# Kernel optimization log

Hardware: AMD Instinct MI355X
Metric: run time of the kernel (lower is better)

Reference implementation:

```python
"""Hybrid bidirectional encoder block with parallel head groups (Hymba-style).

One layer:
  h  = RMSNorm(x)
  z  = h @ W_in                       -> [q | k | v | u] column partition
  ya = 2-D neighbourhood attention(q, k, v)   (16 heads x 64, QK-norm, 2-D rel-pos bias)
  ys = bidirectional S5 (u)           (64 channel groups x 16, 64-dim complex state per group) + GELU + GLU
  x  = x + concat(RMSNorm(ya), RMSNorm(ys)) @ W_out
  x  = x + SwiGLU(RMSNorm(x))

Inputs: x [BATCH, SEQ, D_MODEL] float32 plus per-layer parameters stacked on a leading DEPTH axis.
Output: [BATCH, SEQ, D_MODEL].
"""
import math
import jax, jax.numpy as jnp
from jax import lax

D_MODEL = 2048
BATCH = 4
SEQ = 4096
DEPTH = 1

GRID_W = 64
WIN_H = 8
WIN_W = 16
ATTN_WIDTH = D_MODEL // 2
SSM_WIDTH = D_MODEL - ATTN_WIDTH
MIX_WIDTH = ATTN_WIDTH + SSM_WIDTH
HEAD_DIM = 64
N_HEADS = ATTN_WIDTH // HEAD_DIM
SSM_GROUP_CH = 16
SSM_GROUPS = SSM_WIDTH // SSM_GROUP_CH
SSM_STATE = 64
N_DIRS = 2
D_FF = ((8 * D_MODEL + 3 * 256 - 1) // (3 * 256)) * 256
IN_WIDTH = 3 * ATTN_WIDTH + SSM_WIDTH
RMS_EPS = 1e-6
NEG_INF = -1e30


def rmsnorm(x, g):
    xf = x.astype(jnp.float32)
    y = xf * lax.rsqrt(jnp.mean(xf * xf, axis=-1, keepdims=True) + RMS_EPS)
    return (y * g.astype(jnp.float32)).astype(x.dtype)


def neighbourhood_attention(q, k, v, q_gain, k_gain, rpb):
    """q,k,v: [B, S, H, Dh]; rpb: [H, 2*WIN_H-1, 2*WIN_W-1]. Returns [B, S, H*Dh]."""
    b, s, h, dh = q.shape
    rows = s // GRID_W
    kh = min(WIN_H, rows)
    q = rmsnorm(q, q_gain)
    k = rmsnorm(k, k_gain)
    qg = q.reshape(b, rows, GRID_W, h, dh)
    kg = k.reshape(b, rows, GRID_W, h, dh)
    vg = v.reshape(b, rows, GRID_W, h, dh)
    r_idx = jnp.arange(rows)
    row_start = jnp.clip(r_idx - kh // 2, 0, rows - kh)
    key_rows = row_start[:, None] + jnp.arange(kh)[None, :]
    k_blk = kg[:, key_rows]
    v_blk = vg[:, key_rows]
    c_idx = jnp.arange(GRID_W)
    col_start = jnp.clip(c_idx - WIN_W // 2, 0, GRID_W - WIN_W)
    col_in = (c_idx[None, :] >= col_start[:, None]) & (c_idx[None, :] < col_start[:, None] + WIN_W)
    dr_idx = key_rows - r_idx[:, None] + (WIN_H - 1)
    dc_idx = jnp.clip(c_idx[None, :] - c_idx[:, None], -(WIN_W - 1), WIN_W - 1) + (WIN_W - 1)
    bias = rpb[:, dr_idx[:, None, :, None], dc_idx[None, :, None, :]].astype(jnp.float32)
    scale = 1.0 / math.sqrt(dh)
    scores = jnp.einsum('brqhd,brikhd->bhrqik', qg, k_blk).astype(jnp.float32) * scale
    scores = jnp.where(col_in[None, None, None, :, None, :], scores + bias[None], NEG_INF)
    p = jax.nn.softmax(scores.reshape(b, h, rows, GRID_W, kh * GRID_W), axis=-1)
    p = p.reshape(b, h, rows, GRID_W, kh, GRID_W).astype(v.dtype)
    out = jnp.einsum('bhrqik,brikhd->brqhd', p, v_blk)
    return out.reshape(b, s, h * dh)


def _linear_recurrence(e1, e2):
    a1, b1 = e1
    a2, b2 = e2
    return a2 * a1, a2 * b1 + b2


def s5_bidirectional(u, a_re, a_im, b_re, b_im, c_re, c_im, log_step, d_skip, w_glu, b_glu):
    """u: [B, S, SSM_WIDTH]. a_*: [2, G, P]; b_*: [2, G, P, C]; c_*: [2, G, C, P];
    log_step: [2, G]; d_skip: [SSM_WIDTH]; w_glu: [SSM_WIDTH, SSM_WIDTH]; b_glu: [SSM_WIDTH]."""
    b, s, _ = u.shape
    ug = u.astype(jnp.float32).reshape(b, s, SSM_GROUPS, SSM_GROUP_CH)
    uc = lax.complex(ug, jnp.zeros_like(ug))
    y = jnp.zeros_like(ug)
    for d in range(N_DIRS):
        lam = lax.complex(jnp.minimum(a_re[d].astype(jnp.float32), -1e-4), a_im[d].astype(jnp.float32))
        dt = jnp.exp(log_step[d].astype(jnp.float32))[:, None]
        lam_bar = jnp.exp(lam * dt)
        b_mat = lax.complex(b_re[d].astype(jnp.float32), b_im[d].astype(jnp.float32))
        b_bar = ((lam_bar - 1.0) / lam)[:, :, None] * b_mat
        c_mat = lax.complex(c_re[d].astype(jnp.float32), c_im[d].astype(jnp.float32))
        bu = jnp.einsum('bsgc,gpc->bsgp', uc, b_bar)
        a_seq = jnp.broadcast_to(lam_bar[None, None], (1, s, SSM_GROUPS, SSM_STATE))
        _, states = lax.associative_scan(_linear_recurrence, (a_seq, bu), reverse=(d == 1), axis=1)
        y = y + jnp.real(jnp.einsum('bsgp,gcp->bsgc', states, c_mat))
    y = y.reshape(b, s, SSM_WIDTH) + d_skip.astype(jnp.float32) * ug.reshape(b, s, SSM_WIDTH)
    y = jax.nn.gelu(y.astype(u.dtype))
    return y * jax.nn.sigmoid(y @ w_glu + b_glu)


def setup_inputs(seed: int = 0) -> dict:
    key = jax.random.key(seed)
    ks = jax.random.split(key, 24)
    f32 = jnp.float32
    L, G, P, C = DEPTH, SSM_GROUPS, SSM_STATE, SSM_GROUP_CH
    nrm = lambda k, shp, sc: jax.random.normal(k, shp, f32) * sc
    a_im_base = jnp.pi * jnp.arange(P, dtype=f32)
    return {
        "x": jax.random.normal(ks[0], (BATCH, SEQ, D_MODEL), f32),
        "g_mix": 1.0 + nrm(ks[1], (L, D_MODEL), 0.05),
        "w_in": nrm(ks[2], (L, D_MODEL, IN_WIDTH), D_MODEL ** -0.5),
        "q_gain": 1.0 + nrm(ks[3], (L, HEAD_DIM), 0.05),
        "k_gain": 1.0 + nrm(ks[4], (L, HEAD_DIM), 0.05),
        "rpb": nrm(ks[5], (L, N_HEADS, 2 * WIN_H - 1, 2 * WIN_W - 1), 0.5),
        "ssm_a_re": -0.5 + nrm(ks[6], (L, N_DIRS, G, P), 0.01),
        "ssm_a_im": a_im_base + nrm(ks[7], (L, N_DIRS, G, P), 0.01),
        "ssm_b_re": nrm(ks[8], (L, N_DIRS, G, P, C), (2 * C) ** -0.5),
        "ssm_b_im": nrm(ks[9], (L, N_DIRS, G, P, C), (2 * C) ** -0.5),
        "ssm_c_re": nrm(ks[10], (L, N_DIRS, G, C, P), (2 * P) ** -0.5),
        "ssm_c_im": nrm(ks[11], (L, N_DIRS, G, C, P), (2 * P) ** -0.5),
        "ssm_log_step": jax.random.uniform(ks[12], (L, N_DIRS, G), f32, math.log(1e-3), math.log(1e-1)),
        "ssm_d": nrm(ks[13], (L, SSM_WIDTH), 1.0),
        "w_glu": nrm(ks[14], (L, SSM_WIDTH, SSM_WIDTH), SSM_WIDTH ** -0.5),
        "b_glu": nrm(ks[15], (L, SSM_WIDTH), 0.02),
        "g_out_attn": 1.0 + nrm(ks[16], (L, ATTN_WIDTH), 0.05),
        "g_out_ssm": 1.0 + nrm(ks[17], (L, SSM_WIDTH), 0.05),
        "w_out": nrm(ks[18], (L, MIX_WIDTH, D_MODEL), MIX_WIDTH ** -0.5),
        "g_ffn": 1.0 + nrm(ks[19], (L, D_MODEL), 0.05),
        "w_ffn_gate": nrm(ks[20], (L, D_MODEL, D_FF), D_MODEL ** -0.5),
        "w_ffn_up": nrm(ks[21], (L, D_MODEL, D_FF), D_MODEL ** -0.5),
        "w_ffn_down": nrm(ks[22], (L, D_FF, D_MODEL), D_FF ** -0.5),
    }


def reference(x, g_mix, w_in, q_gain, k_gain, rpb, ssm_a_re, ssm_a_im, ssm_b_re, ssm_b_im,
              ssm_c_re, ssm_c_im, ssm_log_step, ssm_d, w_glu, b_glu, g_out_attn, g_out_ssm,
              w_out, g_ffn, w_ffn_gate, w_ffn_up, w_ffn_down):
    b, s, _ = x.shape
    for l in range(DEPTH):
        h = rmsnorm(x, g_mix[l])
        z = h @ w_in[l]
        q, k, v, u = jnp.split(z, [ATTN_WIDTH, 2 * ATTN_WIDTH, 3 * ATTN_WIDTH], axis=-1)
        q = q.reshape(b, s, N_HEADS, HEAD_DIM)
        k = k.reshape(b, s, N_HEADS, HEAD_DIM)
        v = v.reshape(b, s, N_HEADS, HEAD_DIM)
        ya = neighbourhood_attention(q, k, v, q_gain[l], k_gain[l], rpb[l])
        ys = s5_bidirectional(u, ssm_a_re[l], ssm_a_im[l], ssm_b_re[l], ssm_b_im[l],
                              ssm_c_re[l], ssm_c_im[l], ssm_log_step[l], ssm_d[l],
                              w_glu[l], b_glu[l])
        y = jnp.concatenate([rmsnorm(ya, g_out_attn[l]), rmsnorm(ys, g_out_ssm[l])], axis=-1)
        x = x + y @ w_out[l]
        h = rmsnorm(x, g_ffn[l])
        x = x + (jax.nn.silu(h @ w_ffn_gate[l]) * (h @ w_ffn_up[l])) @ w_ffn_down[l]
    return x
```

## Files before the change

### kernel.hip

```cpp
#include <hip/hip_runtime.h>
#include <cstdio>
#include <cstdint>

#define DUP_PHASE (-1)
#ifndef MK_N_LAUNCHES
#define MK_N_LAUNCHES 1
#endif

#define GAS __attribute__((address_space(1)))
#define LAS __attribute__((address_space(3)))
typedef unsigned short bf16_t;
typedef short bf16x8 __attribute__((ext_vector_type(8)));
typedef short s16x4 __attribute__((ext_vector_type(4)));
typedef float f32x4 __attribute__((ext_vector_type(4)));
typedef float f32x2 __attribute__((ext_vector_type(2)));
typedef unsigned u32x4 __attribute__((ext_vector_type(4)));
typedef unsigned u32x2 __attribute__((ext_vector_type(2)));

constexpr int BATCH = 4, SEQ = 4096, DM = 2048, M = BATCH * SEQ;
constexpr int AW = 1024, SW = 1024, NH = 16, HD = 64, NQKV = 3 * AW, INW = 4096, DFF = 5632;
constexpr int GRIDW = 64, NROWS = SEQ / GRIDW;
constexpr int SG = 64, SC = 16, SP = 64;
constexpr int CL = 32, NCH = SEQ / CL, RCH = M / CL;
constexpr int KS5 = CL * SC + 256;
constexpr float RMS_EPS = 1e-6f;
constexpr int NPHASE = 7;

constexpr size_t MiB = 1u << 20;
constexpr size_t WS_CTL = 0, CTL_ZERO_BYTES = 65536;
constexpr size_t WS_WIN = 1 * MiB, WS_WGLU = 17 * MiB, WS_WOUT = 19 * MiB, WS_WGU = 27 * MiB, WS_WD = 71 * MiB;
constexpr size_t WS_WST = 93 * MiB, WS_TW = 109 * MiB, WS_LAML = 157 * MiB;
constexpr size_t WS_XN = 158 * MiB;
constexpr size_t WS_BIG = 222 * MiB;
constexpr size_t WS_A5 = WS_BIG + 96 * MiB, WS_E = WS_BIG + 144 * MiB;
constexpr size_t WS_YAYS = 398 * MiB, WS_SSQ = 462 * MiB, WS_END = 464 * MiB;
constexpr size_t WS_SSQA16 = WS_SSQ, WS_SSQA = WS_SSQ + 1 * MiB, WS_SSQS4 = WS_SSQA + 65536, WS_SSQX8 = WS_SSQS4 + 4 * 65536;
constexpr int CW_BAR = 4096;
static_assert((size_t)(CW_BAR + 3456) * 4 <= CTL_ZERO_BYTES, "ctl");

constexpr int RING_BYTES = 131072;
constexpr int MISC_OFF = 143360;
constexpr int LDS_BYTES = 147456;

__device__ __forceinline__ unsigned cvt_pk_bf16(float lo, float hi) { unsigned r; asm volatile("v_cvt_pk_bf16_f32 %0, %1, %2" : "=v"(r) : "v"(lo), "v"(hi)); return r; }
__device__ __forceinline__ float bf_lo(unsigned w) { return __uint_as_float(w << 16); }
__device__ __forceinline__ float bf_hi(unsigned w) { return __uint_as_float(w & 0xffff0000u); }
__device__ __forceinline__ float fast_rcp(float x) { return __builtin_amdgcn_rcpf(x); }
__device__ __forceinline__ float fast_exp2(float x) { return __builtin_amdgcn_exp2f(x); }
__device__ __forceinline__ float sigmoidf_(float x) { return fast_rcp(1.0f + fast_exp2(-1.44269504089f * x)); }
__device__ __forceinline__ float gelu_tanh(float x) { const float t = x * (1.0f + 0.044715f * x * x); return x * fast_rcp(1.0f + fast_exp2(-2.30220818f * t)); }
__device__ __forceinline__ float wave_sum(float v) {
#pragma unroll
    for (int o = 1; o < 64; o <<= 1) v += __shfl_xor(v, o);
    return v;
}

namespace pg8 {
constexpr int BM = 256, BK = 64, HALF = 128, HTB = HALF * BK * 2, NXCD = 8, WGM = 8;
__host__ __device__ __forceinline__ int lds_byte(int r, int c) { const int st = (r >> 4) * 2 + (c >> 5), rr = r & 15, cc = c & 31, ob = rr * 64 + cc * 2; return st * 1024 + (ob ^ (((ob >> 9) & 1) << 5)); }
__host__ __device__ __forceinline__ void stage_rc(int b, int& R, int& C) { const int st = b / 1024, sb = b % 1024, swz = sb ^ (((sb >> 9) & 1) << 5); R = (st >> 1) * 16 + swz / 64; C = (st & 1) * 32 + (swz % 64) / 2; }
__host__ __device__ __forceinline__ int perm32(int rho) { const int n = rho >> 4, i = rho & 15; return 8 * (i >> 2) + 4 * n + (i & 3); }

struct Unit { int pm, pn, g, kh; };
struct Gemm { const bf16_t* A; const bf16_t* Bt; int lda, ldb, K; size_t sA, sB; };

struct StaticOrder {
    int nM, nN, nwg, G, c;
    __device__ void init(int M_, int N_, int G_, int c_) { nM = M_ / BM; nN = N_ / BM; nwg = nM * nN; G = G_; c = c_; }
    __device__ bool next(int i, Unit& u) const {
        const long L = (long)i * G + c; if (L >= nwg) return false;
        int wgid = (int)L; { const int q = nwg / NXCD, r = nwg % NXCD, xcd = wgid % NXCD, off = wgid / NXCD; wgid = (xcd < r ? xcd * (q + 1) : r * (q + 1) + (xcd - r) * q) + off; }
        const int nig = WGM * nN, gid = wgid / nig, fm = gid * WGM, gsz = (nM - fm) < WGM ? (nM - fm) : WGM;
        u.pm = fm + ((wgid % nig) % gsz); u.pn = (wgid % nig) / gsz; u.g = 0; u.kh = 0; return true;
    }
};
struct SplitKOrder {
    StaticOrder so;
    __device__ bool next(int i, Unit& u) const { if (!so.next(i >> 1, u)) return false; u.kh = i & 1; return true; }
};
struct ListOrder {
    int n; Unit u0, u1;
    __device__ bool next(int i, Unit& u) const { if (i >= n) return false; u = i == 0 ? u0 : u1; return true; }
};
struct BatchOrder {
    int nM, nN, nwg, G, c;
    __device__ void init(int nM_, int nN_, int nb, int G_, int c_) { nM = nM_; nN = nN_; nwg = nM * nN * nb; G = G_; c = c_; }
    __device__ bool next(int i, Unit& u) const {
        const long L = (long)i * G + c; if (L >= nwg) return false;
        const int l = (int)L; u.pn = l % nN; u.pm = (l / nN) % nM; u.g = (l / (nN * nM)) % SG; u.kh = 0; return true;
    }
};

template <class Epi, class Sched>
__device__ __forceinline__ void gemm_phase(LAS unsigned char* lds, const Gemm g, const Sched& S, const Epi& E) {
    int tid = threadIdx.x; asm volatile("" : "+v"(tid));
    const int wid = __builtin_amdgcn_readfirstlane(tid >> 6), lane = tid & 63, wr = wid >> 2, wc = wid & 3, fr = lane & 15, fq = lane >> 4;
    const int K = g.K, nt = K / BK;
    unsigned voffA[2], voffB[2];
#pragma unroll
    for (int i = 0; i < 2; ++i) { int R, C; stage_rc(tid * 16 + i * 8192, R, C); const int Rb = Epi::PERM ? ((R & ~31) + perm32(R & 31)) : R;
        voffA[i] = (unsigned)(R * g.lda + C) * 2u; voffB[i] = (unsigned)(Rb * g.ldb + C) * 2u; }
    const size_t kstep = (size_t)(BK * 2);
    const size_t hstepA = (size_t)HALF * g.lda * 2, hstepB = (size_t)HALF * g.ldb * 2;
    const unsigned ldsw = (unsigned)wid * 1024u;
    const int aoff = lds_byte(wr * 64 + fr, fq * 8), boff = lds_byte(wc * 32 + fr, fq * 8);
#define PG8_SA(b, h) (((b) * 2 + (h)) * HTB)
#define PG8_SB(b, h) ((4 + (b) * 2 + (h)) * HTB)
#define PG8_STAGE(bufoff, gbase, voff) do { _Pragma("unroll") for (int _i = 0; _i < 2; ++_i) \
        __builtin_amdgcn_global_load_lds((const unsigned*)((const char*)(gbase) + (voff)[_i]), (LAS unsigned*)(lds + (bufoff) + ldsw + _i * 8192), 16, 0, 0); } while (0)
#define PG8_LDA(dst, b, h) do { _Pragma("unroll") for (int m = 0; m < 4; ++m) _Pragma("unroll") for (int k = 0; k < 2; ++k) dst[m][k] = *(const LAS bf16x8*)(lds + PG8_SA(b, h) + aoff + m * 2048 + k * 1024); } while (0)
#define PG8_LDB(dst, b, h) do { _Pragma("unroll") for (int n = 0; n < 2; ++n) _Pragma("unroll") for (int k = 0; k < 2; ++k) dst[n][k] = *(const LAS bf16x8*)(lds + PG8_SB(b, h) + boff + n * 2048 + k * 1024); } while (0)
#define PG8_MMA(ai, bj, At, Bt) do { __builtin_amdgcn_s_setprio(1); _Pragma("unroll") for (int m = 0; m < 4; ++m) _Pragma("unroll") for (int n = 0; n < 2; ++n) _Pragma("unroll") for (int k = 0; k < 2; ++k) \
        acc[ai][bj][m][n] = __builtin_amdgcn_mfma_f32_16x16x32_bf16(Bt[n][k], At[m][k], acc[ai][bj][m][n], 0, 0, 0); __builtin_amdgcn_s_setprio(0); } while (0)
#define PG8_WAIT_V(n) asm volatile("s_waitcnt vmcnt(" #n ")" ::: "memory")
#define PG8_WAIT_L(n) asm volatile("s_waitcnt lgkmcnt(" #n ")" ::: "memory")
#define PG8_BAR __builtin_amdgcn_s_barrier()
#define PG8_SCHED __builtin_amdgcn_sched_barrier(0)
    Unit cur, nxt; int ui = 0;
    if (!S.next(0, cur)) return;
    f32x4 acc[2][2][4][2];
#pragma unroll
    for (int a = 0; a < 2; ++a)
#pragma unroll
        for (int b = 0; b < 2; ++b)
#pragma unroll
            for (int m = 0; m < 4; ++m)
#pragma unroll
                for (int n = 0; n < 2; ++n) acc[a][b][m][n] = (f32x4){0.f, 0.f, 0.f, 0.f};
    bf16x8 At[4][2], B0[2][2], B1[2][2];
    const char* cA = (const char*)g.A + ((size_t)cur.g * g.sA + (size_t)cur.pm * BM * g.lda + (size_t)cur.kh * K) * 2;
    const char* cB = (const char*)g.Bt + ((size_t)cur.g * g.sB + (size_t)cur.pn * BM * g.ldb + (size_t)cur.kh * K) * 2;
    PG8_STAGE(PG8_SB(0, 0), cB, voffB); PG8_STAGE(PG8_SB(0, 1), cB + hstepB, voffB); PG8_STAGE(PG8_SA(0, 0), cA, voffA); PG8_STAGE(PG8_SA(0, 1), cA + hstepA, voffA);
    if (wr == 1) PG8_BAR;
    PG8_WAIT_V(2); PG8_BAR;
    PG8_STAGE(PG8_SB(1, 0), cB + kstep, voffB); PG8_STAGE(PG8_SA(1, 0), cA + kstep, voffA); PG8_STAGE(PG8_SB(1, 1), cB + hstepB + kstep, voffB);
    PG8_WAIT_V(6); PG8_BAR;
    for (;;) {
        const bool has_next = S.next(ui + 1, nxt);
        const char* nA = has_next ? (const char*)g.A + ((size_t)nxt.g * g.sA + (size_t)nxt.pm * BM * g.lda + (size_t)nxt.kh * K) * 2 : cA;
        const char* nB = has_next ? (const char*)g.Bt + ((size_t)nxt.g * g.sB + (size_t)nxt.pn * BM * g.ldb + (size_t)nxt.kh * K) * 2 : cB;
        for (int t = 0; t < nt; t += 2) {
            const bool last = (t == nt - 2);
            const char* a1 = cA + (size_t)(t + 1) * kstep;
            const char* a2 = last ? nA : cA + (size_t)(t + 2) * kstep; const char* b2 = last ? nB : cB + (size_t)(t + 2) * kstep;
            const char* a3 = a2 + kstep; const char* b3 = b2 + kstep;
            PG8_LDB(B0, 0, 0); PG8_LDB(B1, 0, 1); PG8_SCHED; PG8_LDA(At, 0, 0); PG8_STAGE(PG8_SA(1, 1), a1 + hstepA, voffA);
            PG8_WAIT_V(8); PG8_WAIT_L(0); PG8_BAR; PG8_MMA(0, 0, At, B0); PG8_MMA(0, 1, At, B1); PG8_BAR; PG8_SCHED;
            PG8_LDA(At, 0, 1); PG8_STAGE(PG8_SB(0, 0), b2, voffB); PG8_STAGE(PG8_SB(0, 1), b2 + hstepB, voffB); PG8_STAGE(PG8_SA(0, 0), a2, voffA);
            PG8_WAIT_V(8); PG8_WAIT_L(0); PG8_BAR; PG8_MMA(1, 0, At, B0); PG8_MMA(1, 1, At, B1); PG8_BAR; PG8_SCHED;
            PG8_LDB(B0, 1, 0); PG8_LDB(B1, 1, 1); PG8_SCHED; PG8_LDA(At, 1, 0); PG8_STAGE(PG8_SA(0, 1), a2 + hstepA, voffA);
            PG8_WAIT_V(8); PG8_WAIT_L(0); PG8_BAR; PG8_MMA(0, 0, At, B0); PG8_MMA(0, 1, At, B1); PG8_BAR; PG8_SCHED;
            PG8_LDA(At, 1, 1); PG8_STAGE(PG8_SB(1, 0), b3, voffB); PG8_STAGE(PG8_SB(1, 1), b3 + hstepB, voffB); PG8_STAGE(PG8_SA(1, 0), a3, voffA);
            PG8_WAIT_V(8); PG8_WAIT_L(0); PG8_BAR; PG8_MMA(1, 0, At, B0); PG8_MMA(1, 1, At, B1); PG8_BAR; PG8_SCHED;
        }
        if (wr == 0) PG8_BAR;
        E(acc, cur, wr, wc, fr, fq);
        if (!has_next) break;
        if (!(Epi::KSPLIT && cur.kh == 0)) {
#pragma unroll
        for (int a = 0; a < 2; ++a)
#pragma unroll
            for (int b = 0; b < 2; ++b)
#pragma unroll
                for (int m = 0; m < 4; ++m)
#pragma unroll
                    for (int n = 0; n < 2; ++n) acc[a][b][m][n] = (f32x4){0.f, 0.f, 0.f, 0.f};
        }
        cur = nxt; cA = nA; cB = nB; ++ui;
        if (wr == 1) PG8_BAR;
    }
    PG8_WAIT_V(0);
    PG8_BAR;
#undef PG8_SA
#undef PG8_SB
#undef PG8_STAGE
#undef PG8_LDA
#undef PG8_LDB
#undef PG8_MMA
#undef PG8_WAIT_V
#undef PG8_WAIT_L
#undef PG8_BAR
#undef PG8_SCHED
}

__device__ __forceinline__ u32x4 pack8(const f32x4 a, const f32x4 b) { u32x4 w; w.x = cvt_pk_bf16(a[0], a[1]); w.y = cvt_pk_bf16(a[2], a[3]); w.z = cvt_pk_bf16(b[0], b[1]); w.w = cvt_pk_bf16(b[2], b[3]); return w; }

struct EpiZ {
    static constexpr bool PERM = true, KSPLIT = false;
    bf16_t* QKV; bf16_t* A5; const float* qg; const float* kg; LAS float* X;
    __device__ __forceinline__ void operator()(f32x4 (&acc)[2][2][4][2], const Unit& u, int wr, int wc, int fr, int fq) const {
        if (u.pn < 8) {
#pragma unroll
            for (int ai = 0; ai < 2; ++ai)
#pragma unroll
                for (int m = 0; m < 4; ++m)
#pragma unroll
                    for (int bj = 0; bj < 2; ++bj) { const f32x4 a0 = acc[ai][bj][m][0], a1 = acc[ai][bj][m][1];
                        float ss = (a0[0] * a0[0] + a0[1] * a0[1]) + (a0[2] * a0[2] + a0[3] * a0[3]) + (a1[0] * a1[0] + a1[1] * a1[1]) + (a1[2] * a1[2] + a1[3] * a1[3]);
                        ss += __shfl_xor(ss, 16); ss += __shfl_xor(ss, 32);
                        if (fq == 0) X[(ai * HALF + wr * 64 + m * 16 + fr) * 8 + bj * 4 + wc] = ss; }
            asm volatile("s_waitcnt lgkmcnt(0)" ::: "memory"); __builtin_amdgcn_s_barrier(); asm volatile("" ::: "memory");
            const float* gp = (u.pn < 4 ? qg : kg) + ((wc & 1) * 32 + 8 * fq); const float gs = u.pn < 4 ? 0.125f * 1.44269504089f : 1.0f;
            const f32x4 g0 = *(const f32x4*)gp * gs, g1 = *(const f32x4*)(gp + 4) * gs;
#pragma unroll
            for (int ai = 0; ai < 2; ++ai)
#pragma unroll
                for (int m = 0; m < 4; ++m) { const int rl = ai * HALF + wr * 64 + m * 16 + fr, row = u.pm * BM + rl;
#pragma unroll
                    for (int bj = 0; bj < 2; ++bj) { const f32x2 pr = *(const LAS f32x2*)(X + rl * 8 + bj * 4 + (wc & 2)); const float rn = __builtin_amdgcn_rsqf((pr.x + pr.y) * (1.0f / HD) + RMS_EPS);
                        const int c8 = u.pn * BM + bj * HALF + wc * 32 + 8 * fq;
                        *(u32x4*)(QKV + (size_t)row * NQKV + c8) = pack8(acc[ai][bj][m][0] * g0 * rn, acc[ai][bj][m][1] * g1 * rn); } }
            return;
        }
#pragma unroll
        for (int ai = 0; ai < 2; ++ai)
#pragma unroll
            for (int m = 0; m < 4; ++m) { const int row = u.pm * BM + ai * HALF + wr * 64 + m * 16 + fr;
#pragma unroll
                for (int bj = 0; bj < 2; ++bj) { const int c8 = u.pn * BM + bj * HALF + wc * 32 + 8 * fq; const u32x4 w = pack8(acc[ai][bj][m][0], acc[ai][bj][m][1]);
                    if (u.pn < 12) *(u32x4*)(QKV + (size_t)row * NQKV + c8) = w;
                    else { const int ch = c8 - NQKV, gg = ch >> 4, c0 = ch & 15, R = row >> 5, s = row & 31; *(u32x4*)(A5 + ((size_t)gg * RCH + R) * KS5 + s * SC + c0) = w; } } }
    }
};
struct EpiE {
    static constexpr bool PERM = false, KSPLIT = false;
    float* E;
    __device__ __forceinline__ void operator()(f32x4 (&acc)[2][2][4][2], const Unit& u, int wr, int wc, int fr, int fq) const {
#pragma unroll
        for (int ai = 0; ai < 2; ++ai)
#pragma unroll
            for (int m = 0; m < 4; ++m) { const int R = u.pm * BM + ai * HALF + wr * 64 + m * 16 + fr; float* rowp = E + ((size_t)u.g * RCH + R) * 256 + wc * 32 + 4 * fq;
#pragma unroll
                for (int bj = 0; bj < 2; ++bj)
#pragma unroll
                    for (int n = 0; n < 2; ++n) *(f32x4*)(rowp + bj * HALF + n * 16) = acc[ai][bj][m][n]; }
    }
};
struct EpiS5Out {
    static constexpr bool PERM = true, KSPLIT = false;
    bf16_t* Yg;
    __device__ __forceinline__ void operator()(f32x4 (&acc)[2][2][4][2], const Unit& u, int wr, int wc, int fr, int fq) const {
#pragma unroll
        for (int ai = 0; ai < 2; ++ai)
#pragma unroll
            for (int m = 0; m < 4; ++m) { const int R = u.pm * BM + ai * HALF + wr * 64 + m * 16 + fr;
#pragma unroll
                for (int bj = 0; bj < 2; ++bj) { const int n8 = u.pn * BM + bj * HALF + wc * 32 + 8 * fq, s = n8 >> 4, c0 = n8 & 15;
                    f32x4 v0 = acc[ai][bj][m][0], v1 = acc[ai][bj][m][1];
#pragma unroll
                    for (int e = 0; e < 4; ++e) { v0[e] = gelu_tanh(v0[e]); v1[e] = gelu_tanh(v1[e]); }
                    *(u32x4*)(Yg + (size_t)(R * CL + s) * SW + u.g * SC + c0) = pack8(v0, v1); } }
    }
};
struct EpiGlu {
    static constexpr bool PERM = true, KSPLIT = false;
    const bf16_t* Yg; const float* bias; bf16_t* YAYS; float* ssq4; LAS float* X;
    __device__ __forceinline__ void operator()(f32x4 (&acc)[2][2][4][2], const Unit& u, int wr, int wc, int fr, int fq) const {
        const int c8b = u.pn * BM + wc * 32 + 8 * fq;
        f32x4 bv[2][2];
#pragma unroll
        for (int bj = 0; bj < 2; ++bj)
#pragma unroll
            for (int n = 0; n < 2; ++n) bv[bj][n] = *(const f32x4*)(bias + c8b + bj * HALF + 4 * n);
#pragma unroll
        for (int ai = 0; ai < 2; ++ai) {
            u32x4 yv[4][2];
#pragma unroll
            for (int m = 0; m < 4; ++m)
#pragma unroll
                for (int bj = 0; bj < 2; ++bj) yv[m][bj] = *(const u32x4*)(Yg + (size_t)(u.pm * BM + ai * HALF + wr * 64 + m * 16 + fr) * SW + c8b + bj * HALF);
#pragma unroll
            for (int m = 0; m < 4; ++m) { const int row = u.pm * BM + ai * HALF + wr * 64 + m * 16 + fr; float ss = 0.f;
#pragma unroll
                for (int bj = 0; bj < 2; ++bj) { const int c8 = c8b + bj * HALF; const u32x4 y = yv[m][bj];
                    const f32x4 a0 = acc[ai][bj][m][0] + bv[bj][0], a1 = acc[ai][bj][m][1] + bv[bj][1];
                    f32x4 v0, v1;
                    v0[0] = bf_lo(y.x) * sigmoidf_(a0[0]); v0[1] = bf_hi(y.x) * sigmoidf_(a0[1]); v0[2] = bf_lo(y.y) * sigmoidf_(a0[2]); v0[3] = bf_hi(y.y) * sigmoidf_(a0[3]);
                    v1[0] = bf_lo(y.z) * sigmoidf_(a1[0]); v1[1] = bf_hi(y.z) * sigmoidf_(a1[1]); v1[2] = bf_lo(y.w) * sigmoidf_(a1[2]); v1[3] = bf_hi(y.w) * sigmoidf_(a1[3]);
#pragma unroll
                    for (int e = 0; e < 4; ++e) ss += v0[e] * v0[e] + v1[e] * v1[e];
                    *(u32x4*)(YAYS + (size_t)row * DM + AW + c8) = pack8(v0, v1); }
                ss += __shfl_xor(ss, 16); ss += __shfl_xor(ss, 32);
                if (fq == 0) X[(ai * HALF + wr * 64 + m * 16 + fr) * 4 + wc] = ss; }
            asm volatile("" ::: "memory"); }
        asm volatile("s_waitcnt lgkmcnt(0)" ::: "memory"); __builtin_amdgcn_s_barrier(); asm volatile("" ::: "memory");
        if (wc == 0 && fq == 0) {
#pragma unroll
            for (int ai = 0; ai < 2; ++ai)
#pragma unroll
                for (int m = 0; m < 4; ++m) { const int rl = ai * HALF + wr * 64 + m * 16 + fr; const f32x4 p = *(const LAS f32x4*)(X + rl * 4);
                    ssq4[(size_t)u.pn * M + u.pm * BM + rl] = (p[0] + p[1]) + (p[2] + p[3]); } }
    }
};
struct EpiRes1 {
    static constexpr bool PERM = true, KSPLIT = true;
    const float* x; bf16_t* XB; const float* ssqa; const float* ssqs4; float* ssqx8; LAS float* X;
    __device__ __forceinline__ void operator()(f32x4 (&acc)[2][2][4][2], const Unit& u, int wr, int wc, int fr, int fq) const {
        if (u.kh == 0) {
#pragma unroll
        for (int ai = 0; ai < 2; ++ai)
#pragma unroll
            for (int m = 0; m < 4; ++m) { const int row = u.pm * BM + ai * HALF + wr * 64 + m * 16 + fr;
                const float sq = (ssqs4[row] + ssqs4[M + row]) + (ssqs4[2 * M + row] + ssqs4[3 * M + row]);
                const float ra = __builtin_amdgcn_rsqf(ssqa[row] * (1.0f / AW) + RMS_EPS), rs = __builtin_amdgcn_rsqf(sq * (1.0f / SW) + RMS_EPS), f = ra * fast_rcp(rs);
#pragma unroll
                for (int bj = 0; bj < 2; ++bj)
#pragma unroll
                    for (int n = 0; n < 2; ++n) acc[ai][bj][m][n] *= f; }
        return; }
        float rsv[2][4];
#pragma unroll
        for (int ai = 0; ai < 2; ++ai)
#pragma unroll
            for (int m = 0; m < 4; ++m) { const int row = u.pm * BM + ai * HALF + wr * 64 + m * 16 + fr;
                const float sq = (ssqs4[row] + ssqs4[M + row]) + (ssqs4[2 * M + row] + ssqs4[3 * M + row]); rsv[ai][m] = __builtin_amdgcn_rsqf(sq * (1.0f / SW) + RMS_EPS); }
#pragma unroll
        for (int am = 0; am < 4; ++am) { const int ai = am >> 1, mb = (am & 1) * 2;
            f32x4 xv[2][2][2];
#pragma unroll
            for (int mm = 0; mm < 2; ++mm)
#pragma unroll
                for (int bj = 0; bj < 2; ++bj) { const float* xp = x + (size_t)(u.pm * BM + ai * HALF + wr * 64 + (mb + mm) * 16 + fr) * DM + u.pn * BM + bj * HALF + wc * 32 + 8 * fq; xv[mm][bj][0] = *(const f32x4*)xp; xv[mm][bj][1] = *(const f32x4*)(xp + 4); }
#pragma unroll
            for (int mm = 0; mm < 2; ++mm) { const int m = mb + mm; const int row = u.pm * BM + ai * HALF + wr * 64 + m * 16 + fr; float ss = 0.f; const float rs = rsv[ai][m];
#pragma unroll
                for (int bj = 0; bj < 2; ++bj) { const size_t off = (size_t)row * DM + u.pn * BM + bj * HALF + wc * 32 + 8 * fq;
                    const f32x4 v0 = xv[mm][bj][0] + acc[ai][bj][m][0] * rs, v1 = xv[mm][bj][1] + acc[ai][bj][m][1] * rs;
#pragma unroll
                    for (int e = 0; e < 4; ++e) ss += v0[e] * v0[e] + v1[e] * v1[e];
                    *(u32x4*)(XB + off) = pack8(v0, v1); }
                ss += __shfl_xor(ss, 16); ss += __shfl_xor(ss, 32);
                if (fq == 0) X[(ai * HALF + wr * 64 + m * 16 + fr) * 4 + wc] = ss; }
            asm volatile("" ::: "memory"); }
        asm volatile("s_waitcnt lgkmcnt(0)" ::: "memory"); __builtin_amdgcn_s_barrier(); asm volatile("" ::: "memory");
        if (wc == 0 && fq == 0) {
#pragma unroll
            for (int ai = 0; ai < 2; ++ai)
#pragma unroll
                for (int m = 0; m < 4; ++m) { const int rl = ai * HALF + wr * 64 + m * 16 + fr; const f32x4 p = *(const LAS f32x4*)(X + rl * 4);
                    ssqx8[(size_t)u.pn * M + u.pm * BM + rl] = (p[0] + p[1]) + (p[2] + p[3]); } }
    }
};
struct EpiSwiGLU {
    static constexpr bool PERM = true, KSPLIT = false;
    bf16_t* H; const float* ssqx8;
    __device__ __forceinline__ void operator()(f32x4 (&acc)[2][2][4][2], const Unit& u, int wr, int wc, int fr, int fq) const {
        float rsv[2][4];
#pragma unroll
        for (int ai = 0; ai < 2; ++ai)
#pragma unroll
            for (int m = 0; m < 4; ++m) { const int row = u.pm * BM + ai * HALF + wr * 64 + m * 16 + fr; float sq = 0.f;
#pragma unroll
                for (int t = 0; t < 8; ++t) sq += ssqx8[(size_t)t * M + row];
                rsv[ai][m] = __builtin_amdgcn_rsqf(sq * (1.0f / DM) + RMS_EPS); }
#pragma unroll
        for (int ai = 0; ai < 2; ++ai)
#pragma unroll
            for (int m = 0; m < 4; ++m) { const int row = u.pm * BM + ai * HALF + wr * 64 + m * 16 + fr; const float rs = rsv[ai][m];
                f32x4 h0, h1;
#pragma unroll
                for (int e = 0; e < 4; ++e) { const float g0 = acc[ai][0][m][0][e] * rs, u0 = acc[ai][1][m][0][e] * rs, g1 = acc[ai][0][m][1][e] * rs, u1 = acc[ai][1][m][1][e] * rs;
                    h0[e] = g0 * sigmoidf_(g0) * u0; h1[e] = g1 * sigmoidf_(g1) * u1; }
                *(u32x4*)(H + (size_t)row * DFF + u.pn * HALF + wc * 32 + 8 * fq) = pack8(h0, h1); }
    }
};
struct EpiRes2 {
    static constexpr bool PERM = true, KSPLIT = false;
    float* out; const bf16_t* XB;
    __device__ __forceinline__ void operator()(f32x4 (&acc)[2][2][4][2], const Unit& u, int wr, int wc, int fr, int fq) const {
#pragma unroll
        for (int ai = 0; ai < 2; ++ai) {
            u32x4 xb[4][2];
#pragma unroll
            for (int m = 0; m < 4; ++m)
#pragma unroll
                for (int bj = 0; bj < 2; ++bj) xb[m][bj] = *(const u32x4*)(XB + (size_t)(u.pm * BM + ai * HALF + wr * 64 + m * 16 + fr) * DM + u.pn * BM + wc * 32 + 8 * fq + bj * HALF);
#pragma unroll
            for (int m = 0; m < 4; ++m) { const size_t roff = (size_t)(u.pm * BM + ai * HALF + wr * 64 + m * 16 + fr) * DM + u.pn * BM + wc * 32 + 8 * fq;
#pragma unroll
                for (int bj = 0; bj < 2; ++bj) { const size_t off = roff + bj * HALF; const u32x4 x4 = xb[m][bj];
                    f32x4 v0, v1; v0[0] = bf_lo(x4.x); v0[1] = bf_hi(x4.x); v0[2] = bf_lo(x4.y); v0[3] = bf_hi(x4.y); v1[0] = bf_lo(x4.z); v1[1] = bf_hi(x4.z); v1[2] = bf_lo(x4.w); v1[3] = bf_hi(x4.w);
                    *(f32x4*)(out + off) = v0 + acc[ai][bj][m][0]; *(f32x4*)(out + off + 4) = v1 + acc[ai][bj][m][1]; } }
            asm volatile("" ::: "memory"); }
    }
};
}

#define RLX_AGENT __ATOMIC_RELAXED, __HIP_MEMORY_SCOPE_AGENT
#define XB_TMO      128
#define XB_XCNT(j)  (256  + 64 * (j))
#define XB_XSUB(j)  (1280 + 64 * (j))
#define XB_XGEN(j)  (2304 + 64 * (j))
#define XB_TOP      3328
#define XB_TOPGEN   3392
#define XCD_BAR_WORDS 3456
#define XB_SPIN_CAP (1u << 24)
__device__ __forceinline__ unsigned xb_ld(unsigned* p)              { return __hip_atomic_load(p, __ATOMIC_RELAXED, __HIP_MEMORY_SCOPE_AGENT); }
__device__ __forceinline__ unsigned xb_add(unsigned* p, unsigned v) { return __hip_atomic_fetch_add(p, v, __ATOMIC_RELAXED, __HIP_MEMORY_SCOPE_AGENT); }
__device__ __forceinline__ unsigned xb_xcc_id() { return (unsigned)__builtin_amdgcn_s_getreg((3 << 11) | 20) & 0xFu; }
#define XB_SPIN(cond, bar) do { unsigned _sp = 0; while (cond) { __builtin_amdgcn_s_sleep(1); \
    if ((++_sp & 255u) == 0u) { if (xb_ld(&(bar)[XB_TMO])) break; if (_sp > XB_SPIN_CAP) { atomicAdd(&(bar)[XB_TMO], 1u); break; } } } } while (0)
struct XcdBarrier { unsigned* bar; unsigned x; volatile LAS unsigned* st; };
__device__ __forceinline__ XcdBarrier xcd_barrier_post(unsigned* bar, volatile LAS unsigned* st) {
    XcdBarrier b; b.bar = bar; b.x = xb_xcc_id(); b.st = st;
    if (threadIdx.x == 0) (void)xb_add(&bar[XB_XCNT(b.x)], 1u);
    return b;
}
__device__ __forceinline__ void xcd_barrier_complete(unsigned* bar, unsigned x, unsigned& nloc, unsigned& nx) {
    const unsigned G = gridDim.x * gridDim.y * gridDim.z;
    unsigned sum, cnt, mine, sp = 0u;
    for (;;) {
        sum = 0u; cnt = 0u; mine = 0u;
#pragma unroll
        for (unsigned j = 0; j < 16; ++j) { const unsigned c = xb_ld(&bar[XB_XCNT(j)]); sum += c; cnt += (c > 0u) ? 1u : 0u; mine = (j == x) ? c : mine; }
        if (sum == G) break;
        __builtin_amdgcn_s_sleep(1);
        if ((++sp & 255u) == 0u) { if (xb_ld(&bar[XB_TMO])) break; if (sp > XB_SPIN_CAP) { atomicAdd(&bar[XB_TMO], 1u); break; } }
    }
    nloc = mine > 0u ? mine : 1u; nx = cnt > 0u ? cnt : 1u;
}
__device__ __forceinline__ void xcd_barrier(const XcdBarrier& b) {
    asm volatile("s_waitcnt vmcnt(0)" ::: "memory");
    __syncthreads();
    if (threadIdx.x == 0) {
        unsigned* bar = b.bar;
        __builtin_amdgcn_s_waitcnt(0);
        unsigned nloc = b.st[0], nx = b.st[1];
        if (nloc == 0u) { xcd_barrier_complete(bar, b.x, nloc, nx); b.st[0] = nloc; b.st[1] = nx; }
        const unsigned old = xb_add(&bar[XB_XSUB(b.x)], 1u);
        const unsigned gen = old / nloc;
        if (old + 1u == (gen + 1u) * nloc) {
            __builtin_amdgcn_fence(__ATOMIC_RELEASE, "agent");
            asm volatile("s_waitcnt vmcnt(0)" ::: "memory");
            const unsigned og = xb_add(&bar[XB_TOP], 1u);
            const unsigned tg = og / nx;
            if (og + 1u == (tg + 1u) * nx) xb_add(&bar[XB_TOPGEN], 1u);
            else XB_SPIN(xb_ld(&bar[XB_TOPGEN]) == tg, bar);
            __builtin_amdgcn_fence(__ATOMIC_ACQUIRE, "agent");
            xb_add(&bar[XB_XGEN(b.x)], 1u);
            asm volatile("s_waitcnt vmcnt(0)" ::: "memory");
        } else {
            XB_SPIN(xb_ld(&bar[XB_XGEN(b.x)]) == gen, bar);
            __builtin_amdgcn_fence(__ATOMIC_ACQUIRE, "agent");
            asm volatile("s_waitcnt vmcnt(0)" ::: "memory");
        }
    }
    __syncthreads();
}

struct Args { const float* in[23]; float* out; unsigned char* ws; int ph_lo, ph_hi, li, dup; };
enum { I_X = 0, I_GMIX, I_WIN, I_QG, I_KG, I_RPB, I_ARE, I_AIM, I_BRE, I_BIM, I_CRE, I_CIM, I_LS, I_D, I_WGLU, I_BGLU, I_GOA, I_GOS, I_WOUT, I_GFFN, I_WG, I_WU, I_WD };

#define LDS_WAIT() asm volatile("s_waitcnt lgkmcnt(0)" ::: "memory")

__device__ __forceinline__ void p0_transpose_item(const float* W, int N, const float* kscale, bf16_t* WT, int ldd, int drow0, int k0, int n0, int lane) {
    const int c = lane >> 3, n4 = (lane & 7) * 4;
    const float* src = W + (size_t)(k0 + 8 * c) * N + n0 + n4;
    f32x4 v[2][8];
#pragma unroll
    for (int h = 0; h < 2; ++h)
#pragma unroll
        for (int i = 0; i < 8; ++i) v[h][i] = __builtin_nontemporal_load((const f32x4*)(src + (size_t)i * N + 32 * h));
    if (kscale) { const f32x4 s0 = *(const f32x4*)(kscale + k0 + 8 * c), s1 = *(const f32x4*)(kscale + k0 + 8 * c + 4);
#pragma unroll
        for (int h = 0; h < 2; ++h)
#pragma unroll
            for (int i = 0; i < 8; ++i) v[h][i] *= (i < 4 ? s0[i & 3] : s1[i & 3]); }
#pragma unroll
    for (int h = 0; h < 2; ++h)
#pragma unroll
        for (int e = 0; e < 4; ++e) { u32x4 o; o.x = cvt_pk_bf16(v[h][0][e], v[h][1][e]); o.y = cvt_pk_bf16(v[h][2][e], v[h][3][e]); o.z = cvt_pk_bf16(v[h][4][e], v[h][5][e]); o.w = cvt_pk_bf16(v[h][6][e], v[h][7][e]);
            *(u32x4*)(WT + (size_t)(drow0 + 32 * h + n4 + e) * ldd + k0 + 8 * c) = o; }
}

__device__ __forceinline__ void dsincos(double a, double& s, double& c) {
    const double k = __builtin_rint(a * 0.63661977236758134308);
    double r = __builtin_fma(-k, 1.57079632679489655800e+00, a);
    r = __builtin_fma(-k, 6.12323399573676603587e-17, r);
    const double r2 = r * r;
    double sp = -7.6471637318198164759e-13; sp = sp * r2 + 1.6059043836821614599e-10; sp = sp * r2 - 2.5052108385441718775e-08; sp = sp * r2 + 2.7557319223985890653e-06;
    sp = sp * r2 - 1.9841269841269841270e-04; sp = sp * r2 + 8.3333333333333333333e-03; sp = sp * r2 - 1.6666666666666666667e-01; sp = sp * r2 * r + r;
    double cp = 4.7794773323873852974e-14; cp = cp * r2 - 1.1470745597729724714e-11; cp = cp * r2 + 2.0876756987868098979e-09; cp = cp * r2 - 2.7557319223985890653e-07;
    cp = cp * r2 + 2.4801587301587301587e-05; cp = cp * r2 - 1.3888888888888888889e-03; cp = cp * r2 + 4.1666666666666666667e-02; cp = cp * r2 - 0.5; cp = cp * r2 + 1.0;
    const int q = (int)((long long)k) & 3;
    s = (q == 0) ? sp : (q == 1) ? cp : (q == 2) ? -sp : -cp;
    c = (q == 0) ? cp : (q == 1) ? -sp : (q == 2) ? -cp : sp;
}

struct S5Params { f32x4 br4, bi4, cr4, ci4; float are, aim, ls; };
__device__ __forceinline__ void p0_s5_params(const Args& a, int g, int tid, S5Params& P) {
    const float* a_re = a.in[I_ARE]; const float* a_im = a.in[I_AIM]; const float* b_re = a.in[I_BRE]; const float* b_im = a.in[I_BIM];
    const float* c_re = a.in[I_CRE]; const float* c_im = a.in[I_CIM]; const float* lstep = a.in[I_LS];
#pragma unroll
    for (int j = 0; j < 4; ++j) { const int i = tid + 512 * j, c = i & 15, p = (i >> 4) & 63, d = i >> 10;
        const size_t bi = (((size_t)d * SG + g) * SP + p) * SC + c, ci = (((size_t)d * SG + g) * SC + c) * SP + p;
        P.br4[j] = b_re[bi]; P.bi4[j] = b_im[bi]; P.cr4[j] = c_re[ci]; P.ci4[j] = c_im[ci]; }
    { const int p = tid & 63, d = (tid >> 6) & 1; P.are = a_re[(d * SG + g) * SP + p]; P.aim = a_im[(d * SG + g) * SP + p]; P.ls = lstep[d * SG + g]; }
}
__device__ __forceinline__ void p0_s5_tables(const Args& a, LAS unsigned char* lds, int g, int q, int tid, const S5Params& P) {
    LAS f32x2* LP = (LAS f32x2*)lds;
    LAS float* Bb = (LAS float*)(lds + 33792);
    LAS f32x2* Cm = (LAS f32x2*)(lds + 50176);
    LAS float* Kt = (LAS float*)(lds + 66560);
    const float* dsk = a.in[I_D];
    unsigned char* ws = a.ws;
    __syncthreads();
    LAS f32x2* Fp = (LAS f32x2*)(Kt);
    if (tid < 128) { const int p = tid & 63, d = tid >> 6;
        const double lre = (double)fminf(P.are, -1e-4f), lim = (double)P.aim, dt = exp((double)P.ls);
        const double mag = exp(lre * dt); double sn, cs; dsincos(lim * dt, sn, cs);
        const double lr = mag * cs, li = mag * sn;
        const double nr = lr - 1.0, ni = li, den = 1.0 / (lre * lre + lim * lim);
        Fp[d * 64 + p] = (f32x2){(float)((nr * lre + ni * lim) * den), (float)((ni * lre - nr * lim) * den)};
        double wr_ = 1.0, wi_ = 0.0;
        for (int tau = 0; tau <= CL; ++tau) { LP[(d * 64 + p) * 33 + tau] = (f32x2){(float)wr_, (float)wi_}; const double t_ = wr_ * lr - wi_ * li; wi_ = wr_ * li + wi_ * lr; wr_ = t_; } }
    __syncthreads();
#pragma unroll
    for (int j = 0; j < 4; ++j) { const int i = tid + 512 * j, c = i & 15, p = (i >> 4) & 63, d = i >> 10; const f32x2 f = Fp[d * 64 + p];
        Bb[(d * 64 + p) * 32 + c] = f.x * P.br4[j] - f.y * P.bi4[j]; Bb[(d * 64 + p) * 32 + 16 + c] = f.x * P.bi4[j] + f.y * P.br4[j];
        Cm[i] = (f32x2){P.cr4[j], P.ci4[j]}; }
    __syncthreads();
    if (q == 0 && tid < 128) { const int p = tid & 63, d = tid >> 6; ((f32x2*)(ws + WS_LAML))[(g * 2 + d) * SP + p] = LP[(d * 64 + p) * 33 + CL]; }
    { const int wv = __builtin_amdgcn_readfirstlane(tid >> 6), l = tid & 63, c16 = l & 15, g4 = l >> 4;
#pragma unroll 1
      for (int d = 0; d < 2; ++d) {
        bf16x8 Bf[4];
#pragma unroll
        for (int ks = 0; ks < 4; ++ks) { float v[8];
#pragma unroll
            for (int j = 0; j < 8; ++j) v[j] = Bb[(d * 64 + 32 * (ks & 1) + 8 * g4 + j) * 32 + (ks >> 1) * 16 + c16];
            u32x4 w; w.x = cvt_pk_bf16(v[0], v[1]); w.y = cvt_pk_bf16(v[2], v[3]); w.z = cvt_pk_bf16(v[4], v[5]); w.w = cvt_pk_bf16(v[6], v[7]); Bf[ks] = __builtin_bit_cast(bf16x8, w); }
#pragma unroll 1
        for (int tt = 0; tt < 4; ++tt) { const int tau = wv + 8 * tt;
            f32x4 acc = (f32x4){0.f, 0.f, 0.f, 0.f};
#pragma unroll
            for (int ks = 0; ks < 2; ++ks) { float gr[8], gi[8];
#pragma unroll
                for (int j = 0; j < 8; ++j) { const int p = 32 * ks + 8 * g4 + j; const f32x2 cm = Cm[(d * 64 + p) * 16 + c16], lp = LP[(d * 64 + p) * 33 + tau];
                    gr[j] = cm.x * lp.x - cm.y * lp.y; gi[j] = -(cm.x * lp.y + cm.y * lp.x); }
                u32x4 wr_, wi_; wr_.x = cvt_pk_bf16(gr[0], gr[1]); wr_.y = cvt_pk_bf16(gr[2], gr[3]); wr_.z = cvt_pk_bf16(gr[4], gr[5]); wr_.w = cvt_pk_bf16(gr[6], gr[7]);
                wi_.x = cvt_pk_bf16(gi[0], gi[1]); wi_.y = cvt_pk_bf16(gi[2], gi[3]); wi_.z = cvt_pk_bf16(gi[4], gi[5]); wi_.w = cvt_pk_bf16(gi[6], gi[7]);
                acc = __builtin_amdgcn_mfma_f32_16x16x32_bf16(__builtin_bit_cast(bf16x8, wr_), Bf[ks], acc, 0, 0, 0);
                acc = __builtin_amdgcn_mfma_f32_16x16x32_bf16(__builtin_bit_cast(bf16x8, wi_), Bf[2 + ks], acc, 0, 0, 0); }
#pragma unroll
            for (int e = 0; e < 4; ++e) Kt[((d * 32 + tau) * 16 + 4 * g4 + e) * 16 + c16] = acc[e]; } } }
    __syncthreads();
    { const int d = q >> 1, ri = q & 1, p = tid >> 3, s0 = (tid & 7) * 4;
      bf16_t* dst = (bf16_t*)(ws + WS_WST) + ((size_t)g * 256 + q * 64 + p) * 512 + s0 * 16;
      float bx_[16], by_[16];
#pragma unroll
      for (int e = 0; e < 16; ++e) { bx_[e] = Bb[(d * 64 + p) * 32 + e]; by_[e] = Bb[(d * 64 + p) * 32 + 16 + e]; }
#pragma unroll
      for (int sp = 0; sp < 4; ++sp) { const int pw = d == 0 ? (CL - 1 - (s0 + sp)) : (s0 + sp); const f32x2 lp = LP[(d * 64 + p) * 33 + pw]; float v[16];
#pragma unroll
          for (int e = 0; e < 16; ++e) v[e] = ri == 0 ? (lp.x * bx_[e] - lp.y * by_[e]) : (lp.x * by_[e] + lp.y * bx_[e]);
          u32x4 w0, w1; w0.x = cvt_pk_bf16(v[0], v[1]); w0.y = cvt_pk_bf16(v[2], v[3]); w0.z = cvt_pk_bf16(v[4], v[5]); w0.w = cvt_pk_bf16(v[6], v[7]);
          w1.x = cvt_pk_bf16(v[8], v[9]); w1.y = cvt_pk_bf16(v[10], v[11]); w1.z = cvt_pk_bf16(v[12], v[13]); w1.w = cvt_pk_bf16(v[14], v[15]);
          *(u32x4*)(dst + sp * 16) = w0; *(u32x4*)(dst + sp * 16 + 8) = w1; } }
    { const int c = tid & 15, s = 8 * q + ((tid >> 4) & 7), hi2 = tid >> 7;
      bf16_t* dst = (bf16_t*)(ws + WS_TW) + ((size_t)g * 512 + s * 16 + c) * KS5;
      const float dsv = dsk[g * SC + c];
#pragma unroll 1
      for (int it = 0; it < 8; ++it) { const int sp = hi2 + 4 * it; f32x4 v[4];
          const LAS f32x4* k0 = (const LAS f32x4*)(Kt + ((sp <= s ? (s - sp) : (32 + sp - s)) * 16 + c) * 16);
#pragma unroll
          for (int e = 0; e < 4; ++e) v[e] = k0[e];
          if (sp == s) { const LAS f32x4* k1 = (const LAS f32x4*)(Kt + (32 * 16 + c) * 16);
#pragma unroll
              for (int e = 0; e < 4; ++e) v[e] += k1[e];
#pragma unroll
              for (int e = 0; e < 4; ++e)
#pragma unroll
                  for (int k = 0; k < 4; ++k) v[e][k] += (c == 4 * e + k) ? dsv : 0.f; }
          u32x4 w0, w1; w0.x = cvt_pk_bf16(v[0][0], v[0][1]); w0.y = cvt_pk_bf16(v[0][2], v[0][3]); w0.z = cvt_pk_bf16(v[1][0], v[1][1]); w0.w = cvt_pk_bf16(v[1][2], v[1][3]);
          w1.x = cvt_pk_bf16(v[2][0], v[2][1]); w1.y = cvt_pk_bf16(v[2][2], v[2][3]); w1.z = cvt_pk_bf16(v[3][0], v[3][1]); w1.w = cvt_pk_bf16(v[3][2], v[3][3]);
          *(u32x4*)(dst + sp * 16) = w0; *(u32x4*)(dst + sp * 16 + 8) = w1; }
      { const int d = hi2 >> 1, ri = hi2 & 1, pw = d == 0 ? (s + 1) : (CL - s);
#pragma unroll 1
        for (int pb = 0; pb < 8; ++pb) { float v[8];
#pragma unroll
            for (int e = 0; e < 8; ++e) { const int p = 8 * pb + e; const f32x2 cm = Cm[(d * 64 + p) * 16 + c], lp = LP[(d * 64 + p) * 33 + pw];
                v[e] = ri == 0 ? (cm.x * lp.x - cm.y * lp.y) : -(cm.x * lp.y + cm.y * lp.x); }
            u32x4 w; w.x = cvt_pk_bf16(v[0], v[1]); w.y = cvt_pk_bf16(v[2], v[3]); w.z = cvt_pk_bf16(v[4], v[5]); w.w = cvt_pk_bf16(v[6], v[7]);
            *(u32x4*)(dst + 512 + hi2 * 64 + 8 * pb) = w; } } }
    __syncthreads();
}

__device__ __forceinline__ void p0_prologue(const Args& a, LAS unsigned char* lds, int vcu, int G, int tid) {
    asm volatile("" : "+v"(tid));
    const int wave = __builtin_amdgcn_readfirstlane(tid >> 6), lane = tid & 63;
    unsigned char* ws = a.ws;
    S5Params P5; p0_s5_params(a, (vcu < SG * 4 ? vcu : SG * 4 - 1) >> 2, tid, P5);
    if (vcu & 1) { for (int it = vcu; it < SG * 4; it += G) { if (it != vcu) p0_s5_params(a, it >> 2, tid, P5); p0_s5_tables(a, lds, it >> 2, it & 3, tid, P5); } }
    const int gw = vcu * 8 + wave, NGW = G * 8;
    constexpr int I_IN = (DM / 64) * (INW / 64), I_GL = (SW / 64) * (SW / 64), I_OUT = (DM / 64) * (DM / 64), I_GU = (DM / 64) * (DFF / 64), I_DN = (DFF / 64) * (DM / 64);
    constexpr int NITEMS = I_IN + I_GL + I_OUT + 2 * I_GU + I_DN;
    for (int it = gw; it < NITEMS; it += NGW) {
        int r = it;
        if (r < I_IN) { const int nb = INW / 64, kb = r / nb, n0 = (r % nb) * 64; p0_transpose_item(a.in[I_WIN], INW, nullptr, (bf16_t*)(ws + WS_WIN), DM, n0, kb * 64, n0, lane); continue; } r -= I_IN;
        if (r < I_GL) { const int nb = SW / 64, kb = r / nb, n0 = (r % nb) * 64; p0_transpose_item(a.in[I_WGLU], SW, nullptr, (bf16_t*)(ws + WS_WGLU), SW, n0, kb * 64, n0, lane); continue; } r -= I_GL;
        if (r < I_OUT) { const int nb = DM / 64, kb = r / nb, n0 = (r % nb) * 64, k0 = kb * 64;
            p0_transpose_item(a.in[I_WOUT], DM, k0 < AW ? a.in[I_GOA] : a.in[I_GOS] - AW, (bf16_t*)(ws + WS_WOUT), DM, n0, k0, n0, lane); continue; } r -= I_OUT;
        if (r < 2 * I_GU) { const int up = r >= I_GU; if (up) r -= I_GU; const int nb = DFF / 64, kb = r / nb, n0 = (r % nb) * 64;
            p0_transpose_item(up ? a.in[I_WU] : a.in[I_WG], DFF, a.in[I_GFFN], (bf16_t*)(ws + WS_WGU), DM, 256 * (n0 >> 7) + (n0 & 127) + (up ? 128 : 0), kb * 64, n0, lane); continue; } r -= 2 * I_GU;
        { const int nb = DM / 64, kb = r / nb, n0 = (r % nb) * 64; p0_transpose_item(a.in[I_WD], DM, nullptr, (bf16_t*)(ws + WS_WD), DFF, n0, kb * 64, n0, lane); }
    }
    const float* x = a.in[I_X]; const float* gm = a.in[I_GMIX]; bf16_t* XN = (bf16_t*)(ws + WS_XN);
    for (int m = gw; m < M; m += 2 * NGW) { const int m1 = m + NGW < M ? m + NGW : m;
        const f32x4* xr0 = (const f32x4*)(x + (size_t)m * DM) + lane; const f32x4* xr1 = (const f32x4*)(x + (size_t)m1 * DM) + lane; f32x4 v0[8], v1[8]; float s0 = 0.f, s1 = 0.f;
#pragma unroll
        for (int j = 0; j < 8; ++j) { v0[j] = __builtin_nontemporal_load(xr0 + 64 * j); v1[j] = __builtin_nontemporal_load(xr1 + 64 * j); }
#pragma unroll
        for (int j = 0; j < 8; ++j) { s0 += (v0[j][0] * v0[j][0] + v0[j][1] * v0[j][1]) + (v0[j][2] * v0[j][2] + v0[j][3] * v0[j][3]); s1 += (v1[j][0] * v1[j][0] + v1[j][1] * v1[j][1]) + (v1[j][2] * v1[j][2] + v1[j][3] * v1[j][3]); }
        const float r0 = 1.0f / sqrtf(wave_sum(s0) * (1.0f / DM) + RMS_EPS), r1 = 1.0f / sqrtf(wave_sum(s1) * (1.0f / DM) + RMS_EPS);
        u32x2* o0 = (u32x2*)(XN + (size_t)m * DM) + lane; u32x2* o1 = (u32x2*)(XN + (size_t)m1 * DM) + lane;
#pragma unroll
        for (int j = 0; j < 8; ++j) { const f32x4 gq = ((const f32x4*)gm)[64 * j + lane]; u32x2 w; w.x = cvt_pk_bf16(v0[j][0] * r0 * gq[0], v0[j][1] * r0 * gq[1]); w.y = cvt_pk_bf16(v0[j][2] * r0 * gq[2], v0[j][3] * r0 * gq[3]); o0[64 * j] = w;
            u32x2 w2; w2.x = cvt_pk_bf16(v1[j][0] * r1 * gq[0], v1[j][1] * r1 * gq[1]); w2.y = cvt_pk_bf16(v1[j][2] * r1 * gq[2], v1[j][3] * r1 * gq[3]); o1[64 * j] = w2; }
    }
    if (!(vcu & 1)) { for (int it = vcu; it < SG * 4; it += G) { if (it != vcu) p0_s5_params(a, it >> 2, tid, P5); p0_s5_tables(a, lds, it >> 2, it & 3, tid, P5); } }
}

constexpr int ATT_PF = 6;
constexpr int KROW = 144, AROW = 160;
constexpr int AHEAD = 64 * AROW;
constexpr int ABUF = 2 * AHEAD;
constexpr int ATT_RPB_OFF = 4 * ABUF;
static_assert(ATT_RPB_OFF + 16 * 465 * 4 <= MISC_OFF, "attention LDS");

__device__ __forceinline__ void attn_phase(const Args& a, LAS unsigned char* lds, volatile LAS unsigned* MISC, int vcu, int G, int has_g2, int tid) {
    asm volatile("" : "+v"(tid));
    const int wave = __builtin_amdgcn_readfirstlane(tid >> 6), lane = tid & 63, ql = lane & 15, g4 = lane >> 4;
    const bf16_t* QKV = (const bf16_t*)(a.ws + WS_BIG); bf16_t* YAYS = (bf16_t*)(a.ws + WS_YAYS); float* ssqa16 = (float*)(a.ws + WS_SSQA16);
    LAS float* rpbL = (LAS float*)(lds + ATT_RPB_OFF);
    for (int i = tid; i < 16 * 465; i += 512) rpbL[i] = a.in[I_RPB][i] * 1.44269504089f;
    const int j = wave & 3, hsel = wave >> 2;
    const int cq = 16 * j + ql, cs = min(max(cq - 8, 0), GRIDW - 16), wb = (j == 0) ? 0 : (j == 1) ? 8 : (j == 2) ? 24 : 32;
    int it_lo, it_hi, it_step;
    if (G == 256) { const int x_ = vcu >> 5, k_ = vcu & 15; it_step = 16; if (has_g2) { it_lo = x_ * 256 + 208 + k_; it_hi = x_ * 256 + 256; } else { it_lo = x_ * 256 + k_; it_hi = x_ * 256 + 208; } }
    else { it_lo = vcu; it_hi = BATCH * NROWS * 8; it_step = G; }
#define ATT_FETCH(dst) do { if (tid == 0) { const int nx_ = ((dst) == 20) ? it_lo : item + it_step; MISC[dst] = (unsigned)(nx_ < it_hi ? nx_ : -1); } } while (0)
    int item = 0;
    ATT_FETCH(20);
    __syncthreads();
    item = __builtin_amdgcn_readfirstlane((int)MISC[20]);
    const int skey = tid >> 3, sch = tid & 7;
    const unsigned ldstK = (unsigned)(skey * KROW + sch * 16), ldstV = (unsigned)(skey * AROW + sch * 16);
    u32x4 R[8][2];
#define ATT_UN(it_) ((((it_) >> 8) << 5) | ((it_) & 31))
#define ATT_HP(it_) (((it_) >> 5) & 7)
#define ATT_BASE(it_) (QKV + ((size_t)(ATT_UN(it_) >> 6) * SEQ + 64 * min(max((ATT_UN(it_) & 63) - 4, 0), NROWS - 8) + skey) * NQKV + AW + 128 * ATT_HP(it_) + 8 * sch)
#define ATT_SRCB(base_, st_, i_) ((base_) + (size_t)((st_) & 7) * 64 * NQKV + ((st_) < 8 ? 0 : AW) + 64 * (i_))
    if (item >= 0) {
#pragma unroll
        for (int p = 0; p <= ATT_PF; ++p)
#pragma unroll
            for (int i = 0; i < 2; ++i) R[p][i] = *(const u32x4*)ATT_SRCB(ATT_BASE(item), p, i);
        *(LAS u32x4*)(lds + ldstK) = R[0][0]; *(LAS u32x4*)(lds + AHEAD + ldstK) = R[0][1];
    }
    while (item >= 0) {
        const int un_ = ATT_UN(item), b = un_ >> 6, r = un_ & 63, hp = ATT_HP(item), h = 2 * hp + hsel, row_start = min(max(r - 4, 0), NROWS - 8);
        ATT_FETCH(21);
        const size_t tq = (size_t)b * SEQ + 64 * r + cq;
        bf16x8 Qf[2];
        { const u32x4* qp = (const u32x4*)(QKV + tq * NQKV + 64 * h + 8 * g4); Qf[0] = __builtin_bit_cast(bf16x8, qp[0]); Qf[1] = __builtin_bit_cast(bf16x8, qp[4]); }
        const LAS float* bl = rpbL + h * 465 + (row_start - r + 7) * 31 + (wb + 4 * g4 - cq + 15);
        f32x4 S[8][2]; bf16x8 Pf[8]; f32x4 O[4]; float sum = 0.f; int nitem = -1;
        const bf16_t* kcur = ATT_BASE(item); const bf16_t* knxt = kcur;
#pragma unroll
        for (int dt = 0; dt < 4; ++dt) O[dt] = (f32x4){0.f, 0.f, 0.f, 0.f};
#pragma unroll
        for (int st = 0; st < 16; ++st) {
            LAS unsigned char* buf = lds + (st & 3) * ABUF;
            { LAS unsigned char* wb_ = lds + ((st + 1) & 3) * ABUF; const unsigned ld_ = ((st + 1) & 15) < 8 ? ldstK : ldstV;
              *(LAS u32x4*)(wb_ + ld_) = R[(st + 1) & 7][0]; *(LAS u32x4*)(wb_ + AHEAD + ld_) = R[(st + 1) & 7][1]; }
            if (st + 1 + ATT_PF < 16) {
#pragma unroll
                for (int i = 0; i < 2; ++i) R[(st + 1 + ATT_PF) & 7][i] = *(const u32x4*)ATT_SRCB(kcur, st + 1 + ATT_PF, i);
            } else {
#pragma unroll
                for (int i = 0; i < 2; ++i) R[(st + 1 + ATT_PF) & 7][i] = *(const u32x4*)ATT_SRCB(knxt, st + 1 + ATT_PF - 16, i);
            }
            asm volatile("s_waitcnt lgkmcnt(0)" ::: "memory"); __builtin_amdgcn_s_barrier(); asm volatile("" ::: "memory");
            if (st == 0) { nitem = __builtin_amdgcn_readfirstlane((int)MISC[21]); const int ni_ = nitem >= 0 ? nitem : item; knxt = ATT_BASE(ni_); }
            const LAS unsigned char* hb = buf + hsel * AHEAD;
            if (st < 8) {
                const int kr = st;
#pragma unroll
                for (int t = 0; t < 2; ++t) {
                    const LAS unsigned char* kp = hb + (wb + 16 * t + ql) * KROW + g4 * 16;
                    const bf16x8 k0 = *(const LAS bf16x8*)kp, k1 = *(const LAS bf16x8*)(kp + 64);
                    f32x4 acc = (f32x4){0.f, 0.f, 0.f, 0.f};
                    acc = __builtin_amdgcn_mfma_f32_16x16x32_bf16(k0, Qf[0], acc, 0, 0, 0);
                    acc = __builtin_amdgcn_mfma_f32_16x16x32_bf16(k1, Qf[1], acc, 0, 0, 0);
#pragma unroll
                    for (int e = 0; e < 4; ++e) { const int ck = wb + 16 * t + 4 * g4 + e;
                        const float bias = bl[kr * 31 + 16 * t + e];
                        acc[e] = (ck >= cs && ck < cs + 16) ? acc[e] + bias : -1e30f; }
                    S[kr][t] = acc; }
                if (st == 7) {
#pragma unroll
                    for (int k2 = 0; k2 < 8; ++k2) { f32x4 p0, p1;
#pragma unroll
                        for (int e = 0; e < 4; ++e) { p0[e] = fast_exp2(S[k2][0][e]); p1[e] = fast_exp2(S[k2][1][e]); sum += p0[e] + p1[e]; }
                        Pf[k2] = __builtin_bit_cast(bf16x8, pg8::pack8(p0, p1)); }
                    sum += __shfl_xor(sum, 16); sum += __shfl_xor(sum, 32);
                }
            } else {
                const int kr = st - 8;
                const LAS unsigned char* rp = hb + (wb + 4 * g4 + ((lane & 15) >> 2)) * AROW + (lane & 3) * 8;
#pragma unroll
                for (int dt = 0; dt < 4; ++dt) {
                    const s16x4 lo = __builtin_amdgcn_ds_read_tr16_b64_v4i16((LAS s16x4*)(rp + dt * 32));
                    const s16x4 hi = __builtin_amdgcn_ds_read_tr16_b64_v4i16((LAS s16x4*)(rp + 16 * AROW + dt * 32));
                    const bf16x8 av = (bf16x8){lo[0], lo[1], lo[2], lo[3], hi[0], hi[1], hi[2], hi[3]};
                    O[dt] = __builtin_amdgcn_mfma_f32_16x16x32_bf16(av, Pf[kr], O[dt], 0, 0, 0); }
            }
        }
        const float inv = fast_rcp(sum); float ssq_acc = 0.f;
        bf16_t* op = YAYS + tq * DM + 64 * h + 4 * g4;
#pragma unroll
        for (int dt = 0; dt < 4; ++dt) { const f32x4 o = O[dt] * inv; ssq_acc += (o[0] * o[0] + o[1] * o[1]) + (o[2] * o[2] + o[3] * o[3]);
            u32x2 w; w.x = cvt_pk_bf16(o[0], o[1]); w.y = cvt_pk_bf16(o[2], o[3]); *(u32x2*)(op + 16 * dt) = w; }
        ssq_acc += __shfl_xor(ssq_acc, 16); ssq_acc += __shfl_xor(ssq_acc, 32);
        if (g4 == 0) ssqa16[tq * 16 + h] = ssq_acc;
        item = nitem;
    }
#undef ATT_FETCH
#undef ATT_BASE
#undef ATT_SRCB
#undef ATT_UN
#undef ATT_HP
}

__device__ __forceinline__ void scan_chain(const Args& a, int g, int pm, int tid) {
    asm volatile("" : "+v"(tid));
    if (tid >= 256) return;
    const float* E = (const float*)(a.ws + WS_E); bf16_t* A5 = (bf16_t*)(a.ws + WS_A5); const f32x2* LAML = (const f32x2*)(a.ws + WS_LAML);
    const int p = tid & 63, d = (tid >> 6) & 1, b = 2 * pm + (tid >> 7);
    const f32x2 lam = LAML[(g * 2 + d) * SP + p];
    float xr = 0.f, xi = 0.f;
    const size_t R0 = (size_t)g * RCH + b * NCH;
#pragma unroll 1
    for (int rd = 0; rd < NCH / 32; ++rd) { float er[32], ei[32];
#pragma unroll
        for (int j = 0; j < 32; ++j) { const int kk = rd * 32 + j, k = d == 0 ? kk : NCH - 1 - kk; const float* ep = E + (R0 + k) * 256 + d * 128 + p; er[j] = ep[0]; ei[j] = ep[64]; }
#pragma unroll
        for (int j = 0; j < 32; ++j) { const int kk = rd * 32 + j, k = d == 0 ? kk : NCH - 1 - kk;
            bf16_t* ap = A5 + (R0 + k) * KS5 + 512 + d * 128 + p; ap[0] = (bf16_t)(cvt_pk_bf16(xr, 0.f) & 0xffffu); ap[64] = (bf16_t)(cvt_pk_bf16(xi, 0.f) & 0xffffu);
            const float nr = lam.x * xr - lam.y * xi + er[j], ni = lam.x * xi + lam.y * xr + ei[j]; xr = nr; xi = ni; } }
}

__global__ void __launch_bounds__(512, 2) hymba_fwd(Args args) {
    extern __shared__ __attribute__((aligned(16))) unsigned char lds_raw[];
    LAS unsigned char* lds = (LAS unsigned char*)lds_raw;
    volatile LAS unsigned* MISC = (volatile LAS unsigned*)(lds + MISC_OFF);
    const int tid = threadIdx.x;
    const int G = gridDim.x; const int bx = blockIdx.x; const int vcu = (G % 8 == 0) ? (bx % 8) * (G / 8) + bx / 8 : bx;
    unsigned char* ws = args.ws;
    unsigned* ctl = (unsigned*)(ws + WS_CTL);
    for (int u = tid; u < (LDS_BYTES - MISC_OFF) / 4; u += 512) MISC[u] = 0u;
    __syncthreads();
    XcdBarrier bar; bar.bar = ctl + CW_BAR; bar.x = 0; bar.st = nullptr;
    if (MK_N_LAUNCHES == 1) bar = xcd_barrier_post(ctl + CW_BAR, MISC + 8);
    const int lo = args.ph_lo, hi = args.ph_hi;
#define IN(k) (lo <= (k) && (k) < hi)
#define SEAM(k) do { if (IN(k) && IN((k) + 1)) xcd_barrier(bar); } while (0)
    bf16_t* WIN = (bf16_t*)(ws + WS_WIN); bf16_t* WGLU = (bf16_t*)(ws + WS_WGLU); bf16_t* WOUT = (bf16_t*)(ws + WS_WOUT); bf16_t* WGU = (bf16_t*)(ws + WS_WGU); bf16_t* WD = (bf16_t*)(ws + WS_WD);
    bf16_t* WST = (bf16_t*)(ws + WS_WST); bf16_t* TW = (bf16_t*)(ws + WS_TW);
    bf16_t* XN = (bf16_t*)(ws + WS_XN); bf16_t* YG = (bf16_t*)(ws + WS_XN); bf16_t* XB = (bf16_t*)(ws + WS_XN);
    bf16_t* QKV = (bf16_t*)(ws + WS_BIG); bf16_t* A5 = (bf16_t*)(ws + WS_A5); float* E = (float*)(ws + WS_E); bf16_t* HB = (bf16_t*)(ws + WS_BIG);
    bf16_t* YAYS = (bf16_t*)(ws + WS_YAYS);
    float* ssqa16 = (float*)(ws + WS_SSQA16); float* ssqa = (float*)(ws + WS_SSQA); float* ssqs4 = (float*)(ws + WS_SSQS4); float* ssqx8 = (float*)(ws + WS_SSQX8);
    LAS float* XL = (LAS float*)(lds + RING_BYTES);

#define REP(k) _Pragma("unroll") for (int rep_ = (DUP_PHASE == (k)) ? 0 : 1; rep_ < 2; ++rep_)
#define ALPHA ((rep_ == 0 && args.dup >= 0) ? 0.0f : 1.0f)
    if (IN(0)) { REP(0) { p0_prologue(args, lds, vcu, G, tid); __syncthreads(); } SEAM(0); }
    if (IN(1)) {
        pg8::Gemm g{XN, WIN, DM, DM, DM, 0, 0}; pg8::StaticOrder S; S.init(M, INW, G, bx);
        pg8::EpiZ Ep{QKV, A5, args.in[I_QG], args.in[I_KG], XL};
        REP(1) pg8::gemm_phase(lds, g, S, Ep);
        SEAM(1);
    }
    if (IN(2)) {
        for (int cidx = bx; cidx < 2 * SG; cidx += G) { const int g_ = cidx >> 1, pm_ = cidx & 1;
            { pg8::Gemm g{A5, WST, KS5, 512, 512, (size_t)RCH * KS5, (size_t)256 * 512}; pg8::ListOrder S; S.n = 1; S.u0.pm = pm_; S.u0.pn = 0; S.u0.g = g_; S.u0.kh = 0; S.u1 = S.u0;
              pg8::EpiE Ep{E};
              pg8::gemm_phase(lds, g, S, Ep); }
            asm volatile("s_waitcnt vmcnt(0)" ::: "memory"); __syncthreads();
            scan_chain(args, g_, pm_, tid);
            asm volatile("s_waitcnt vmcnt(0)" ::: "memory"); __syncthreads();
            { pg8::Gemm g{A5, TW, KS5, KS5, KS5, (size_t)RCH * KS5, (size_t)512 * KS5}; pg8::ListOrder S; S.n = 2; S.u0.pm = pm_; S.u0.pn = 0; S.u0.g = g_; S.u0.kh = 0; S.u1 = S.u0; S.u1.pn = 1;
              pg8::EpiS5Out Ep{YG};
              pg8::gemm_phase(lds, g, S, Ep); }
        }
        __syncthreads();
        attn_phase(args, lds, MISC, vcu, G, bx < 2 * SG ? 1 : 0, tid);
        SEAM(2);
    }
    if (IN(3)) {
        pg8::Gemm g{YG, WGLU, SW, SW, SW, 0, 0}; pg8::StaticOrder S; S.init(M, SW, G, bx);
        for (int t = vcu * 512 + tid; t < M; t += G * 512) { const f32x4* p = (const f32x4*)(ssqa16 + (size_t)t * 16); const f32x4 s0 = p[0], s1 = p[1], s2 = p[2], s3 = p[3];
            const f32x4 sv = (s0 + s1) + (s2 + s3); ssqa[t] = (sv[0] + sv[1]) + (sv[2] + sv[3]); }
        REP(3) { pg8::EpiGlu Ep{YG, args.in[I_BGLU], YAYS, ssqs4, XL}; pg8::gemm_phase(lds, g, S, Ep); }
        SEAM(3);
    }
    if (IN(4)) {
        pg8::Gemm g{YAYS, WOUT, DM, DM, AW, 0, 0}; pg8::SplitKOrder S; S.so.init(M, DM, G, bx);
        REP(4) { pg8::EpiRes1 Ep{args.in[I_X], XB, ssqa, ssqs4, ssqx8, XL}; pg8::gemm_phase(lds, g, S, Ep); }
        SEAM(4);
    }
    if (IN(5)) {
        pg8::Gemm g{XB, WGU, DM, DM, DM, 0, 0}; pg8::StaticOrder S; S.init(M, 2 * DFF, G, bx);
        pg8::EpiSwiGLU Ep{HB, ssqx8};
        REP(5) pg8::gemm_phase(lds, g, S, Ep);
        SEAM(5);
    }
    if (IN(6)) {
        pg8::Gemm g{HB, WD, DFF, DFF, DFF, 0, 0}; pg8::StaticOrder S; S.init(M, DM, G, bx);
        REP(6) { pg8::EpiRes2 Ep{args.out, XB}; pg8::gemm_phase(lds, g, S, Ep); }
    }
#undef IN
#undef SEAM
}

extern "C" void kernel_launch(void* const* d_in, const int* in_sizes, int n_in, void* d_out, int out_size, void* d_ws, size_t ws_size, hipStream_t stream) {
    static int grid = 0;
    if (grid == 0) {
        if (n_in != 23 || in_sizes[0] != M * DM || out_size != M * DM || ws_size < WS_END) { fprintf(stderr, "kernel_launch: unexpected shapes (n_in %d, in0 %d, out %d, ws %zu < %zu)\n", n_in, n_in > 0 ? in_sizes[0] : -1, out_size, ws_size, (size_t)WS_END); grid = -1; return; }
        int dev = 0, cus = 0, per_cu = 0;
        if (hipGetDevice(&dev) != hipSuccess || hipDeviceGetAttribute(&cus, hipDeviceAttributeMultiprocessorCount, dev) != hipSuccess) { grid = -1; return; }
        if (hipFuncSetAttribute((const void*)hymba_fwd, hipFuncAttributeMaxDynamicSharedMemorySize, LDS_BYTES) != hipSuccess) { fprintf(stderr, "kernel_launch: hipFuncSetAttribute failed\n"); grid = -1; return; }
        if (hipOccupancyMaxActiveBlocksPerMultiprocessor(&per_cu, (const void*)hymba_fwd, 512, LDS_BYTES) != hipSuccess || per_cu < 1) { fprintf(stderr, "kernel_launch: occupancy query says %d blocks per CU\n", per_cu); (void)hipGetLastError(); per_cu = 1; }
        grid = cus;
    }
    if (grid < 0) return;
    (void)hipMemsetAsync((char*)d_ws + WS_CTL, 0, CTL_ZERO_BYTES, stream);
    Args a{}; a.dup = DUP_PHASE;
    for (int i = 0; i < 23; ++i) a.in[i] = (const float*)d_in[i];
    a.out = (float*)d_out; a.ws = (unsigned char*)d_ws;
    if (MK_N_LAUNCHES == 1) {
        a.ph_lo = 0; a.ph_hi = NPHASE; a.li = 0;
        hipLaunchKernelGGL(hymba_fwd, dim3(grid), dim3(512), LDS_BYTES, stream, a);
    } else {
        for (int li = 0; li < NPHASE; ++li) { a.ph_lo = li; a.ph_hi = li + 1; a.li = li; hipLaunchKernelGGL(hymba_fwd, dim3(grid), dim3(512), LDS_BYTES, stream, a); }
    }
}
```

Measured before the change: 1.479 ms.

## Defer input RMSNorm into GEMM epilogue, reuse bf16 x, restage attention pipeline

Result: faster. 1.448 ms (-2.1%).

```diff
diff --git a/kernel.hip b/kernel.hip
--- a/kernel.hip
+++ b/kernel.hip
@@ -33,8 +33,9 @@
 constexpr size_t WS_XN = 158 * MiB;
 constexpr size_t WS_BIG = 222 * MiB;
 constexpr size_t WS_A5 = WS_BIG + 96 * MiB, WS_E = WS_BIG + 144 * MiB;
-constexpr size_t WS_YAYS = 398 * MiB, WS_SSQ = 462 * MiB, WS_END = 464 * MiB;
-constexpr size_t WS_SSQA16 = WS_SSQ, WS_SSQA = WS_SSQ + 1 * MiB, WS_SSQS4 = WS_SSQA + 65536, WS_SSQX8 = WS_SSQS4 + 4 * 65536;
+constexpr size_t WS_YAYS = 398 * MiB, WS_SSQ = 462 * MiB, WS_YG = 464 * MiB, WS_END = 496 * MiB;
+constexpr size_t WS_SSQA16 = WS_SSQ, WS_SSQA = WS_SSQ + 1 * MiB, WS_SSQS4 = WS_SSQA + 65536, WS_SSQX8 = WS_SSQS4 + 4 * 65536, WS_SSQ0 = WS_SSQX8 + 8 * 65536;
+static_assert(WS_SSQ0 + 65536 <= WS_END, "ssq");
 constexpr int CW_BAR = 4096;
 static_assert((size_t)(CW_BAR + 3456) * 4 <= CTL_ZERO_BYTES, "ctl");
 
@@ -187,8 +188,13 @@
 
 struct EpiZ {
     static constexpr bool PERM = true, KSPLIT = false;
-    bf16_t* QKV; bf16_t* A5; const float* qg; const float* kg; LAS float* X;
+    bf16_t* QKV; bf16_t* A5; const float* qg; const float* kg; LAS float* X; const float* ssq0;
     __device__ __forceinline__ void operator()(f32x4 (&acc)[2][2][4][2], const Unit& u, int wr, int wc, int fr, int fq) const {
+        float rs0[2][4];
+#pragma unroll
+        for (int ai = 0; ai < 2; ++ai)
+#pragma unroll
+            for (int m = 0; m < 4; ++m) rs0[ai][m] = __builtin_amdgcn_rsqf(ssq0[u.pm * BM + ai * HALF + wr * 64 + m * 16 + fr] * (1.0f / DM) + RMS_EPS);
         if (u.pn < 8) {
 #pragma unroll
             for (int ai = 0; ai < 2; ++ai)
@@ -207,7 +213,7 @@
 #pragma unroll
                 for (int m = 0; m < 4; ++m) { const int rl = ai * HALF + wr * 64 + m * 16 + fr, row = u.pm * BM + rl;
 #pragma unroll
-                    for (int bj = 0; bj < 2; ++bj) { const f32x2 pr = *(const LAS f32x2*)(X + rl * 8 + bj * 4 + (wc & 2)); const float rn = __builtin_amdgcn_rsqf((pr.x + pr.y) * (1.0f / HD) + RMS_EPS);
+                    for (int bj = 0; bj < 2; ++bj) { const f32x2 pr = *(const LAS f32x2*)(X + rl * 8 + bj * 4 + (wc & 2)); const float r0 = rs0[ai][m], rn = r0 * __builtin_amdgcn_rsqf((pr.x + pr.y) * (r0 * r0) * (1.0f / HD) + RMS_EPS);
                         const int c8 = u.pn * BM + bj * HALF + wc * 32 + 8 * fq;
                         *(u32x4*)(QKV + (size_t)row * NQKV + c8) = pack8(acc[ai][bj][m][0] * g0 * rn, acc[ai][bj][m][1] * g1 * rn); } }
             return;
@@ -217,7 +223,7 @@
 #pragma unroll
             for (int m = 0; m < 4; ++m) { const int row = u.pm * BM + ai * HALF + wr * 64 + m * 16 + fr;
 #pragma unroll
-                for (int bj = 0; bj < 2; ++bj) { const int c8 = u.pn * BM + bj * HALF + wc * 32 + 8 * fq; const u32x4 w = pack8(acc[ai][bj][m][0], acc[ai][bj][m][1]);
+                for (int bj = 0; bj < 2; ++bj) { const int c8 = u.pn * BM + bj * HALF + wc * 32 + 8 * fq; const u32x4 w = pack8(acc[ai][bj][m][0] * rs0[ai][m], acc[ai][bj][m][1] * rs0[ai][m]);
                     if (u.pn < 12) *(u32x4*)(QKV + (size_t)row * NQKV + c8) = w;
                     else { const int ch = c8 - NQKV, gg = ch >> 4, c0 = ch & 15, R = row >> 5, s = row & 31; *(u32x4*)(A5 + ((size_t)gg * RCH + R) * KS5 + s * SC + c0) = w; } } }
     }
@@ -294,7 +300,7 @@
 };
 struct EpiRes1 {
     static constexpr bool PERM = true, KSPLIT = true;
-    const float* x; bf16_t* XB; const float* ssqa; const float* ssqs4; float* ssqx8; LAS float* X;
+    const bf16_t* xb; bf16_t* XB; const float* ssqa; const float* ssqs4; float* ssqx8; LAS float* X;
     __device__ __forceinline__ void operator()(f32x4 (&acc)[2][2][4][2], const Unit& u, int wr, int wc, int fr, int fq) const {
         if (u.kh == 0) {
 #pragma unroll
@@ -316,16 +322,17 @@
                 const float sq = (ssqs4[row] + ssqs4[M + row]) + (ssqs4[2 * M + row] + ssqs4[3 * M + row]); rsv[ai][m] = __builtin_amdgcn_rsqf(sq * (1.0f / SW) + RMS_EPS); }
 #pragma unroll
         for (int am = 0; am < 4; ++am) { const int ai = am >> 1, mb = (am & 1) * 2;
-            f32x4 xv[2][2][2];
+            u32x4 xv[2][2];
 #pragma unroll
             for (int mm = 0; mm < 2; ++mm)
 #pragma unroll
-                for (int bj = 0; bj < 2; ++bj) { const float* xp = x + (size_t)(u.pm * BM + ai * HALF + wr * 64 + (mb + mm) * 16 + fr) * DM + u.pn * BM + bj * HALF + wc * 32 + 8 * fq; xv[mm][bj][0] = *(const f32x4*)xp; xv[mm][bj][1] = *(const f32x4*)(xp + 4); }
+                for (int bj = 0; bj < 2; ++bj) xv[mm][bj] = *(const u32x4*)(xb + (size_t)(u.pm * BM + ai * HALF + wr * 64 + (mb + mm) * 16 + fr) * DM + u.pn * BM + bj * HALF + wc * 32 + 8 * fq);
 #pragma unroll
             for (int mm = 0; mm < 2; ++mm) { const int m = mb + mm; const int row = u.pm * BM + ai * HALF + wr * 64 + m * 16 + fr; float ss = 0.f; const float rs = rsv[ai][m];
 #pragma unroll
                 for (int bj = 0; bj < 2; ++bj) { const size_t off = (size_t)row * DM + u.pn * BM + bj * HALF + wc * 32 + 8 * fq;
-                    const f32x4 v0 = xv[mm][bj][0] + acc[ai][bj][m][0] * rs, v1 = xv[mm][bj][1] + acc[ai][bj][m][1] * rs;
+                    const u32x4 x4 = xv[mm][bj]; f32x4 x0, x1; x0[0] = bf_lo(x4.x); x0[1] = bf_hi(x4.x); x0[2] = bf_lo(x4.y); x0[3] = bf_hi(x4.y); x1[0] = bf_lo(x4.z); x1[1] = bf_hi(x4.z); x1[2] = bf_lo(x4.w); x1[3] = bf_hi(x4.w);
+                    const f32x4 v0 = x0 + acc[ai][bj][m][0] * rs, v1 = x1 + acc[ai][bj][m][1] * rs;
 #pragma unroll
                     for (int e = 0; e < 4; ++e) ss += v0[e] * v0[e] + v1[e] * v1[e];
                     *(u32x4*)(XB + off) = pack8(v0, v1); }
@@ -357,11 +364,15 @@
         for (int ai = 0; ai < 2; ++ai)
 #pragma unroll
             for (int m = 0; m < 4; ++m) { const int row = u.pm * BM + ai * HALF + wr * 64 + m * 16 + fr; const float rs = rsv[ai][m];
-                f32x4 h0, h1;
-#pragma unroll
-                for (int e = 0; e < 4; ++e) { const float g0 = acc[ai][0][m][0][e] * rs, u0 = acc[ai][1][m][0][e] * rs, g1 = acc[ai][0][m][1][e] * rs, u1 = acc[ai][1][m][1][e] * rs;
-                    h0[e] = g0 * sigmoidf_(g0) * u0; h1[e] = g1 * sigmoidf_(g1) * u1; }
-                *(u32x4*)(H + (size_t)row * DFF + u.pn * HALF + wc * 32 + 8 * fq) = pack8(h0, h1); }
+                const float nrs = rs * -1.44269504089f, rs2 = rs * rs; f32x4 hv[2];
+#pragma unroll
+                for (int n = 0; n < 2; ++n)
+#pragma unroll
+                    for (int hf = 0; hf < 2; ++hf) { const f32x2 ga = (f32x2){acc[ai][0][m][n][2 * hf], acc[ai][0][m][n][2 * hf + 1]}, ua = (f32x2){acc[ai][1][m][n][2 * hf], acc[ai][1][m][n][2 * hf + 1]};
+                        const f32x2 t = ga * nrs; f32x2 ev; ev.x = fast_exp2(t.x); ev.y = fast_exp2(t.y);
+                        const f32x2 dv = ev + 1.0f; f32x2 rv; rv.x = fast_rcp(dv.x); rv.y = fast_rcp(dv.y);
+                        const f32x2 hh = ((ga * ua) * rs2) * rv; hv[n][2 * hf] = hh.x; hv[n][2 * hf + 1] = hh.y; }
+                *(u32x4*)(H + (size_t)row * DFF + u.pn * HALF + wc * 32 + 8 * fq) = pack8(hv[0], hv[1]); }
     }
 };
 struct EpiRes2 {
@@ -597,7 +608,7 @@
     constexpr int NITEMS = I_IN + I_GL + I_OUT + 2 * I_GU + I_DN;
     for (int it = gw; it < NITEMS; it += NGW) {
         int r = it;
-        if (r < I_IN) { const int nb = INW / 64, kb = r / nb, n0 = (r % nb) * 64; p0_transpose_item(a.in[I_WIN], INW, nullptr, (bf16_t*)(ws + WS_WIN), DM, n0, kb * 64, n0, lane); continue; } r -= I_IN;
+        if (r < I_IN) { const int nb = INW / 64, kb = r / nb, n0 = (r % nb) * 64; p0_transpose_item(a.in[I_WIN], INW, a.in[I_GMIX], (bf16_t*)(ws + WS_WIN), DM, n0, kb * 64, n0, lane); continue; } r -= I_IN;
         if (r < I_GL) { const int nb = SW / 64, kb = r / nb, n0 = (r % nb) * 64; p0_transpose_item(a.in[I_WGLU], SW, nullptr, (bf16_t*)(ws + WS_WGLU), SW, n0, kb * 64, n0, lane); continue; } r -= I_GL;
         if (r < I_OUT) { const int nb = DM / 64, kb = r / nb, n0 = (r % nb) * 64, k0 = kb * 64;
             p0_transpose_item(a.in[I_WOUT], DM, k0 < AW ? a.in[I_GOA] : a.in[I_GOS] - AW, (bf16_t*)(ws + WS_WOUT), DM, n0, k0, n0, lane); continue; } r -= I_OUT;
@@ -605,18 +616,18 @@
             p0_transpose_item(up ? a.in[I_WU] : a.in[I_WG], DFF, a.in[I_GFFN], (bf16_t*)(ws + WS_WGU), DM, 256 * (n0 >> 7) + (n0 & 127) + (up ? 128 : 0), kb * 64, n0, lane); continue; } r -= 2 * I_GU;
         { const int nb = DM / 64, kb = r / nb, n0 = (r % nb) * 64; p0_transpose_item(a.in[I_WD], DM, nullptr, (bf16_t*)(ws + WS_WD), DFF, n0, kb * 64, n0, lane); }
     }
-    const float* x = a.in[I_X]; const float* gm = a.in[I_GMIX]; bf16_t* XN = (bf16_t*)(ws + WS_XN);
+    const float* x = a.in[I_X]; bf16_t* XN = (bf16_t*)(ws + WS_XN); float* ssq0 = (float*)(ws + WS_SSQ0);
     for (int m = gw; m < M; m += 2 * NGW) { const int m1 = m + NGW < M ? m + NGW : m;
         const f32x4* xr0 = (const f32x4*)(x + (size_t)m * DM) + lane; const f32x4* xr1 = (const f32x4*)(x + (size_t)m1 * DM) + lane; f32x4 v0[8], v1[8]; float s0 = 0.f, s1 = 0.f;
 #pragma unroll
         for (int j = 0; j < 8; ++j) { v0[j] = __builtin_nontemporal_load(xr0 + 64 * j); v1[j] = __builtin_nontemporal_load(xr1 + 64 * j); }
-#pragma unroll
-        for (int j = 0; j < 8; ++j) { s0 += (v0[j][0] * v0[j][0] + v0[j][1] * v0[j][1]) + (v0[j][2] * v0[j][2] + v0[j][3] * v0[j][3]); s1 += (v1[j][0] * v1[j][0] + v1[j][1] * v1[j][1]) + (v1[j][2] * v1[j][2] + v1[j][3] * v1[j][3]); }
-        const float r0 = 1.0f / sqrtf(wave_sum(s0) * (1.0f / DM) + RMS_EPS), r1 = 1.0f / sqrtf(wave_sum(s1) * (1.0f / DM) + RMS_EPS);
         u32x2* o0 = (u32x2*)(XN + (size_t)m * DM) + lane; u32x2* o1 = (u32x2*)(XN + (size_t)m1 * DM) + lane;
 #pragma unroll
-        for (int j = 0; j < 8; ++j) { const f32x4 gq = ((const f32x4*)gm)[64 * j + lane]; u32x2 w; w.x = cvt_pk_bf16(v0[j][0] * r0 * gq[0], v0[j][1] * r0 * gq[1]); w.y = cvt_pk_bf16(v0[j][2] * r0 * gq[2], v0[j][3] * r0 * gq[3]); o0[64 * j] = w;
-            u32x2 w2; w2.x = cvt_pk_bf16(v1[j][0] * r1 * gq[0], v1[j][1] * r1 * gq[1]); w2.y = cvt_pk_bf16(v1[j][2] * r1 * gq[2], v1[j][3] * r1 * gq[3]); o1[64 * j] = w2; }
+        for (int j = 0; j < 8; ++j) { s0 += (v0[j][0] * v0[j][0] + v0[j][1] * v0[j][1]) + (v0[j][2] * v0[j][2] + v0[j][3] * v0[j][3]); s1 += (v1[j][0] * v1[j][0] + v1[j][1] * v1[j][1]) + (v1[j][2] * v1[j][2] + v1[j][3] * v1[j][3]);
+            u32x2 w; w.x = cvt_pk_bf16(v0[j][0], v0[j][1]); w.y = cvt_pk_bf16(v0[j][2], v0[j][3]); o0[64 * j] = w;
+            u32x2 w2; w2.x = cvt_pk_bf16(v1[j][0], v1[j][1]); w2.y = cvt_pk_bf16(v1[j][2], v1[j][3]); o1[64 * j] = w2; }
+        s0 = wave_sum(s0); s1 = wave_sum(s1);
+        if (lane == 0) { ssq0[m] = s0; ssq0[m1] = s1; }
     }
     if (!(vcu & 1)) { for (int it = vcu; it < SG * 4; it += G) { if (it != vcu) p0_s5_params(a, it >> 2, tid, P5); p0_s5_tables(a, lds, it >> 2, it & 3, tid, P5); } }
 }
@@ -625,7 +636,8 @@
 constexpr int KROW = 144, AROW = 160;
 constexpr int AHEAD = 64 * AROW;
 constexpr int ABUF = 2 * AHEAD;
-constexpr int ATT_RPB_OFF = 4 * ABUF;
+constexpr int ABUF2 = 2 * ABUF;
+constexpr int ATT_RPB_OFF = 2 * ABUF2;
 static_assert(ATT_RPB_OFF + 16 * 465 * 4 <= MISC_OFF, "attention LDS");
 
 __device__ __forceinline__ void attn_phase(const Args& a, LAS unsigned char* lds, volatile LAS unsigned* MISC, int vcu, int G, int has_g2, int tid) {
@@ -646,17 +658,15 @@
     item = __builtin_amdgcn_readfirstlane((int)MISC[20]);
     const int skey = tid >> 3, sch = tid & 7;
     const unsigned ldstK = (unsigned)(skey * KROW + sch * 16), ldstV = (unsigned)(skey * AROW + sch * 16);
-    u32x4 R[8][2];
+    u32x4 R[4][4];
 #define ATT_UN(it_) ((((it_) >> 8) << 5) | ((it_) & 31))
 #define ATT_HP(it_) (((it_) >> 5) & 7)
 #define ATT_BASE(it_) (QKV + ((size_t)(ATT_UN(it_) >> 6) * SEQ + 64 * min(max((ATT_UN(it_) & 63) - 4, 0), NROWS - 8) + skey) * NQKV + AW + 128 * ATT_HP(it_) + 8 * sch)
-#define ATT_SRCB(base_, st_, i_) ((base_) + (size_t)((st_) & 7) * 64 * NQKV + ((st_) < 8 ? 0 : AW) + 64 * (i_))
-    if (item >= 0) {
-#pragma unroll
-        for (int p = 0; p <= ATT_PF; ++p)
-#pragma unroll
-            for (int i = 0; i < 2; ++i) R[p][i] = *(const u32x4*)ATT_SRCB(ATT_BASE(item), p, i);
-        *(LAS u32x4*)(lds + ldstK) = R[0][0]; *(LAS u32x4*)(lds + AHEAD + ldstK) = R[0][1];
+#define ATT_SRC2(base_, s_, rr_, i_) ((base_) + (size_t)((((s_) & 3) * 2) + (rr_)) * 64 * NQKV + ((s_) < 4 ? 0 : AW) + 64 * (i_))
+#define ATT_LOAD(slot_, base_, s_) do { _Pragma("unroll") for (int rr_ = 0; rr_ < 2; ++rr_) _Pragma("unroll") for (int i_ = 0; i_ < 2; ++i_) R[slot_][rr_ * 2 + i_] = *(const u32x4*)ATT_SRC2(base_, s_, rr_, i_); } while (0)
+    if (item >= 0) { const bf16_t* kb0 = ATT_BASE(item);
+#pragma unroll
+        for (int p = 0; p < 3; ++p) ATT_LOAD(p, kb0, p);
     }
     while (item >= 0) {
         const int un_ = ATT_UN(item), b = un_ >> 6, r = un_ & 63, hp = ATT_HP(item), h = 2 * hp + hsel, row_start = min(max(r - 4, 0), NROWS - 8);
@@ -670,51 +680,49 @@
 #pragma unroll
         for (int dt = 0; dt < 4; ++dt) O[dt] = (f32x4){0.f, 0.f, 0.f, 0.f};
 #pragma unroll
-        for (int st = 0; st < 16; ++st) {
-            LAS unsigned char* buf = lds + (st & 3) * ABUF;
-            { LAS unsigned char* wb_ = lds + ((st + 1) & 3) * ABUF; const unsigned ld_ = ((st + 1) & 15) < 8 ? ldstK : ldstV;
-              *(LAS u32x4*)(wb_ + ld_) = R[(st + 1) & 7][0]; *(LAS u32x4*)(wb_ + AHEAD + ld_) = R[(st + 1) & 7][1]; }
-            if (st + 1 + ATT_PF < 16) {
-#pragma unroll
-                for (int i = 0; i < 2; ++i) R[(st + 1 + ATT_PF) & 7][i] = *(const u32x4*)ATT_SRCB(kcur, st + 1 + ATT_PF, i);
-            } else {
-#pragma unroll
-                for (int i = 0; i < 2; ++i) R[(st + 1 + ATT_PF) & 7][i] = *(const u32x4*)ATT_SRCB(knxt, st + 1 + ATT_PF - 16, i);
-            }
+        for (int st = 0; st < 8; ++st) {
+            LAS unsigned char* buf = lds + (st & 1) * ABUF2;
+            { const unsigned ld_ = st < 4 ? ldstK : ldstV;
+#pragma unroll
+              for (int rr = 0; rr < 2; ++rr) { *(LAS u32x4*)(buf + rr * ABUF + ld_) = R[st & 3][rr * 2]; *(LAS u32x4*)(buf + rr * ABUF + AHEAD + ld_) = R[st & 3][rr * 2 + 1]; } }
+            if (st + 3 < 8) ATT_LOAD((st + 3) & 3, kcur, st + 3); else ATT_LOAD((st + 3) & 3, knxt, st + 3 - 8);
             asm volatile("s_waitcnt lgkmcnt(0)" ::: "memory"); __builtin_amdgcn_s_barrier(); asm volatile("" ::: "memory");
             if (st == 0) { nitem = __builtin_amdgcn_readfirstlane((int)MISC[21]); const int ni_ = nitem >= 0 ? nitem : item; knxt = ATT_BASE(ni_); }
-            const LAS unsigned char* hb = buf + hsel * AHEAD;
-            if (st < 8) {
-                const int kr = st;
-#pragma unroll
-                for (int t = 0; t < 2; ++t) {
-                    const LAS unsigned char* kp = hb + (wb + 16 * t + ql) * KROW + g4 * 16;
-                    const bf16x8 k0 = *(const LAS bf16x8*)kp, k1 = *(const LAS bf16x8*)(kp + 64);
-                    f32x4 acc = (f32x4){0.f, 0.f, 0.f, 0.f};
-                    acc = __builtin_amdgcn_mfma_f32_16x16x32_bf16(k0, Qf[0], acc, 0, 0, 0);
-                    acc = __builtin_amdgcn_mfma_f32_16x16x32_bf16(k1, Qf[1], acc, 0, 0, 0);
-#pragma unroll
-                    for (int e = 0; e < 4; ++e) { const int ck = wb + 16 * t + 4 * g4 + e;
-                        const float bias = bl[kr * 31 + 16 * t + e];
-                        acc[e] = (ck >= cs && ck < cs + 16) ? acc[e] + bias : -1e30f; }
-                    S[kr][t] = acc; }
-                if (st == 7) {
-#pragma unroll
-                    for (int k2 = 0; k2 < 8; ++k2) { f32x4 p0, p1;
-#pragma unroll
-                        for (int e = 0; e < 4; ++e) { p0[e] = fast_exp2(S[k2][0][e]); p1[e] = fast_exp2(S[k2][1][e]); sum += p0[e] + p1[e]; }
-                        Pf[k2] = __builtin_bit_cast(bf16x8, pg8::pack8(p0, p1)); }
-                    sum += __shfl_xor(sum, 16); sum += __shfl_xor(sum, 32);
+#pragma unroll
+            for (int rr = 0; rr < 2; ++rr) {
+                const LAS unsigned char* hb = buf + rr * ABUF + hsel * AHEAD;
+                if (st < 4) {
+                    const int kr = 2 * st + rr;
+#pragma unroll
+                    for (int t = 0; t < 2; ++t) {
+                        const LAS unsigned char* kp = hb + (wb + 16 * t + ql) * KROW + g4 * 16;
+                        const bf16x8 k0 = *(const LAS bf16x8*)kp, k1 = *(const LAS bf16x8*)(kp + 64);
+                        f32x4 acc = (f32x4){0.f, 0.f, 0.f, 0.f};
+                        acc = __builtin_amdgcn_mfma_f32_16x16x32_bf16(k0, Qf[0], acc, 0, 0, 0);
+                        acc = __builtin_amdgcn_mfma_f32_16x16x32_bf16(k1, Qf[1], acc, 0, 0, 0);
+#pragma unroll
+                        for (int e = 0; e < 4; ++e) { const int ck = wb + 16 * t + 4 * g4 + e;
+                            const float bias = bl[kr * 31 + 16 * t + e];
+                            acc[e] = (ck >= cs && ck < cs + 16) ? acc[e] + bias : -1e30f; }
+                        S[kr][t] = acc; }
+                } else {
+                    const int kr = 2 * (st - 4) + rr;
+                    const LAS unsigned char* rp = hb + (wb + 4 * g4 + ((lane & 15) >> 2)) * AROW + (lane & 3) * 8;
+#pragma unroll
+                    for (int dt = 0; dt < 4; ++dt) {
+                        const s16x4 lo = __builtin_amdgcn_ds_read_tr16_b64_v4i16((LAS s16x4*)(rp + dt * 32));
+                        const s16x4 hi = __builtin_amdgcn_ds_read_tr16_b64_v4i16((LAS s16x4*)(rp + 16 * AROW + dt * 32));
+                        const bf16x8 av = (bf16x8){lo[0], lo[1], lo[2], lo[3], hi[0], hi[1], hi[2], hi[3]};
+                        O[dt] = __builtin_amdgcn_mfma_f32_16x16x32_bf16(av, Pf[kr], O[dt], 0, 0, 0); }
                 }
-            } else {
-                const int kr = st - 8;
-                const LAS unsigned char* rp = hb + (wb + 4 * g4 + ((lane & 15) >> 2)) * AROW + (lane & 3) * 8;
-#pragma unroll
-                for (int dt = 0; dt < 4; ++dt) {
-                    const s16x4 lo = __builtin_amdgcn_ds_read_tr16_b64_v4i16((LAS s16x4*)(rp + dt * 32));
-                    const s16x4 hi = __builtin_amdgcn_ds_read_tr16_b64_v4i16((LAS s16x4*)(rp + 16 * AROW + dt * 32));
-                    const bf16x8 av = (bf16x8){lo[0], lo[1], lo[2], lo[3], hi[0], hi[1], hi[2], hi[3]};
-                    O[dt] = __builtin_amdgcn_mfma_f32_16x16x32_bf16(av, Pf[kr], O[dt], 0, 0, 0); }
+            }
+            if (st == 3) {
+#pragma unroll
+                for (int k2 = 0; k2 < 8; ++k2) { f32x4 p0, p1;
+#pragma unroll
+                    for (int e = 0; e < 4; ++e) { p0[e] = fast_exp2(S[k2][0][e]); p1[e] = fast_exp2(S[k2][1][e]); sum += p0[e] + p1[e]; }
+                    Pf[k2] = __builtin_bit_cast(bf16x8, pg8::pack8(p0, p1)); }
+                sum += __shfl_xor(sum, 16); sum += __shfl_xor(sum, 32);
             }
         }
         const float inv = fast_rcp(sum); float ssq_acc = 0.f;
@@ -728,7 +736,8 @@
     }
 #undef ATT_FETCH
 #undef ATT_BASE
-#undef ATT_SRCB
+#undef ATT_SRC2
+#undef ATT_LOAD
 #undef ATT_UN
 #undef ATT_HP
 }
@@ -768,7 +777,7 @@
 #define SEAM(k) do { if (IN(k) && IN((k) + 1)) xcd_barrier(bar); } while (0)
     bf16_t* WIN = (bf16_t*)(ws + WS_WIN); bf16_t* WGLU = (bf16_t*)(ws + WS_WGLU); bf16_t* WOUT = (bf16_t*)(ws + WS_WOUT); bf16_t* WGU = (bf16_t*)(ws + WS_WGU); bf16_t* WD = (bf16_t*)(ws + WS_WD);
     bf16_t* WST = (bf16_t*)(ws + WS_WST); bf16_t* TW = (bf16_t*)(ws + WS_TW);
-    bf16_t* XN = (bf16_t*)(ws + WS_XN); bf16_t* YG = (bf16_t*)(ws + WS_XN); bf16_t* XB = (bf16_t*)(ws + WS_XN);
+    bf16_t* XN = (bf16_t*)(ws + WS_XN); bf16_t* YG = (bf16_t*)(ws + WS_YG); bf16_t* XB = (bf16_t*)(ws + WS_XN);
     bf16_t* QKV = (bf16_t*)(ws + WS_BIG); bf16_t* A5 = (bf16_t*)(ws + WS_A5); float* E = (float*)(ws + WS_E); bf16_t* HB = (bf16_t*)(ws + WS_BIG);
     bf16_t* YAYS = (bf16_t*)(ws + WS_YAYS);
     float* ssqa16 = (float*)(ws + WS_SSQA16); float* ssqa = (float*)(ws + WS_SSQA); float* ssqs4 = (float*)(ws + WS_SSQS4); float* ssqx8 = (float*)(ws + WS_SSQX8);
@@ -779,7 +788,7 @@
     if (IN(0)) { REP(0) { p0_prologue(args, lds, vcu, G, tid); __syncthreads(); } SEAM(0); }
     if (IN(1)) {
         pg8::Gemm g{XN, WIN, DM, DM, DM, 0, 0}; pg8::StaticOrder S; S.init(M, INW, G, bx);
-        pg8::EpiZ Ep{QKV, A5, args.in[I_QG], args.in[I_KG], XL};
+        pg8::EpiZ Ep{QKV, A5, args.in[I_QG], args.in[I_KG], XL, (const float*)(ws + WS_SSQ0)};
         REP(1) pg8::gemm_phase(lds, g, S, Ep);
         SEAM(1);
     }
@@ -808,7 +817,7 @@
     }
     if (IN(4)) {
         pg8::Gemm g{YAYS, WOUT, DM, DM, AW, 0, 0}; pg8::SplitKOrder S; S.so.init(M, DM, G, bx);
-        REP(4) { pg8::EpiRes1 Ep{args.in[I_X], XB, ssqa, ssqs4, ssqx8, XL}; pg8::gemm_phase(lds, g, S, Ep); }
+        REP(4) { pg8::EpiRes1 Ep{XN, XB, ssqa, ssqs4, ssqx8, XL}; pg8::gemm_phase(lds, g, S, Ep); }
         SEAM(4);
     }
     if (IN(5)) {
```
